# Performance work log

Measured on AMD Instinct MI355X. Metric: run time of the kernel, lower is better.

The kernel has to match this reference:

```python
"""One layer of a hybrid bidirectional encoder trunk (parallel head groups, Hymba-style),
applied with the same weights to two request groups.

Inputs:  x_prompt (BATCH, SEQ, D_MODEL), x_sample (DEC_BATCH, DEC_SEQ, D_MODEL),
         mem_prompt (BATCH, MEM_TOKENS, D_MODEL), mem_sample (DEC_BATCH, MEM_TOKENS, D_MODEL),
         plus layer weights stacked over DEPTH.
Outputs: (y_prompt (BATCH, SEQ, D_MODEL), y_sample (DEC_BATCH, DEC_SEQ, D_MODEL)).

Per layer:
  h = x + W_out [ NA(q_a,k_a,v_a) || DiffAttn(rope(q_b), rope(k_b), v_b) ],  [q_a..v_b] = RMSNorm(x) W_in
  h = h + MemCrossAttn(RMSNorm(h), RMSNorm(mem))
  h = h + SwiGLU(RMSNorm(h))
followed by one final RMSNorm.
"""
import math
import jax, jax.numpy as jnp
from jax import lax
import numpy as np

D_MODEL = 2048
BATCH = 2
SEQ = 16384
DEPTH = 1
DEC_BATCH = 4
DEC_SEQ = 4096

GRID_W = 64
NA_HEADS = 8
NA_HD = 128
NA_WIN_ROWS = 8
NA_WIN_COLS = 16
DIFF_HEADS = 8
DIFF_DK = 64
DIFF_DV = 2 * DIFF_DK
Q_BLOCK = 128
ROPE_THETA = 10000.0
MEM_TOKENS = 256
MEM_HEADS = 4
MEM_HD = D_MODEL // MEM_HEADS
D_FF = ((8 * D_MODEL // 3 + 255) // 256) * 256
NA_W = NA_HEADS * NA_HD
DIFF_QK_W = DIFF_HEADS * 2 * DIFF_DK
DIFF_V_W = DIFF_HEADS * DIFF_DV
MIX_W = NA_W + DIFF_V_W
IN_W = 3 * NA_W + 2 * DIFF_QK_W + DIFF_V_W
RMS_EPS = 1e-6
SUBLN_EPS = 1e-5


def rms_norm(x, g, eps=RMS_EPS):
    xf = x.astype(jnp.float32)
    y = xf * lax.rsqrt(jnp.mean(xf * xf, axis=-1, keepdims=True) + eps)
    return (y * g.astype(jnp.float32)).astype(x.dtype)


def rotary_tables(T):
    inv = 1.0 / (ROPE_THETA ** (jnp.arange(0, DIFF_DK, 2, dtype=jnp.float32) / DIFF_DK))
    ang = jnp.arange(T, dtype=jnp.float32)[:, None] * inv[None, :]
    ang = jnp.concatenate([ang, ang], axis=-1)
    return jnp.cos(ang), jnp.sin(ang)


def apply_rope(x, cos, sin):
    c = cos[None, :, None, None, :]
    s = sin[None, :, None, None, :]
    xf = x.astype(jnp.float32)
    x1, x2 = jnp.split(xf, 2, axis=-1)
    rot = jnp.concatenate([-x2, x1], axis=-1)
    return (xf * c + rot * s).astype(x.dtype)


def neighbourhood_attention(q, k, v, rpb):
    """2-D neighbourhood attention. q,k,v: (B, T, NA_HEADS, NA_HD); rpb: (NA_HEADS, 2*NA_WIN_ROWS-1, 2*NA_WIN_COLS-1)."""
    B, T = q.shape[0], q.shape[1]
    rows = T // GRID_W
    wr = min(NA_WIN_ROWS, rows)
    q4 = q.reshape(B, rows, GRID_W, NA_HEADS, NA_HD)
    k4 = k.reshape(B, rows, GRID_W, NA_HEADS, NA_HD)
    v4 = v.reshape(B, rows, GRID_W, NA_HEADS, NA_HD)
    col_start = np.clip(np.arange(GRID_W) - NA_WIN_COLS // 2, 0, GRID_W - NA_WIN_COLS)
    col_idx = col_start[:, None] + np.arange(NA_WIN_COLS)[None, :]
    dc_idx = col_idx - np.arange(GRID_W)[:, None] + (NA_WIN_COLS - 1)
    scale = NA_HD ** -0.5

    def row_block(r):
        rs = jnp.clip(r - wr // 2, 0, rows - wr)
        q_r = lax.dynamic_index_in_dim(q4, r, axis=1, keepdims=False)
        k_rows = lax.dynamic_slice_in_dim(k4, rs, wr, axis=1)
        v_rows = lax.dynamic_slice_in_dim(v4, rs, wr, axis=1)
        k_win = k_rows[:, :, col_idx]
        v_win = v_rows[:, :, col_idx]
        dr_idx = rs + jnp.arange(wr) - r + (NA_WIN_ROWS - 1)
        bias = rpb[:, dr_idx[None, :, None], dc_idx[:, None, :]]
        s = jnp.einsum('bchd,bicjhd->bhcij', q_r, k_win).astype(jnp.float32) * scale
        s = s + bias.astype(jnp.float32)[None]
        p = jax.nn.softmax(s.reshape(B, NA_HEADS, GRID_W, wr * NA_WIN_COLS), axis=-1)
        p = p.reshape(B, NA_HEADS, GRID_W, wr, NA_WIN_COLS).astype(v.dtype)
        return jnp.einsum('bhcij,bicjhd->bchd', p, v_win)

    out = lax.map(row_block, jnp.arange(rows, dtype=jnp.int32))
    return out.transpose(1, 0, 2, 3, 4).reshape(B, T, NA_W)


def differential_attention(q, k, v, lam, g_subln, lam_init):
    """q,k: (B, T, H, 2, DIFF_DK) (already rotated); v: (B, T, H, DIFF_DV)."""
    B, T = q.shape[0], q.shape[1]
    nblk = T // Q_BLOCK
    scale = DIFF_DK ** -0.5
    qb = q.reshape(B, nblk, Q_BLOCK, DIFF_HEADS, 2, DIFF_DK).transpose(1, 0, 2, 3, 4, 5)

    def q_block(qi):
        s = jnp.einsum('bqhsd,bkhsd->bhsqk', qi, k).astype(jnp.float32) * scale
        p = jax.nn.softmax(s, axis=-1)
        a = (p[:, :, 0] - lam * p[:, :, 1]).astype(v.dtype)
        return jnp.einsum('bhqk,bkhd->bqhd', a, v)

    o = lax.map(q_block, qb).transpose(1, 0, 2, 3, 4).reshape(B, T, DIFF_HEADS, DIFF_DV)
    o = rms_norm(o, g_subln, eps=SUBLN_EPS) * (1.0 - lam_init)
    return o.reshape(B, T, DIFF_V_W)


def memory_cross_attention(h, mem, g_x, g_mem, w_mq, w_mkv, w_mo):
    B, T = h.shape[0], h.shape[1]
    M = mem.shape[1]
    hn = rms_norm(h, g_x)
    mn = rms_norm(mem, g_mem)
    q = (hn @ w_mq).reshape(B, T, MEM_HEADS, MEM_HD)
    kv = mn @ w_mkv
    k = kv[..., :D_MODEL].reshape(B, M, MEM_HEADS, MEM_HD)
    v = kv[..., D_MODEL:].reshape(B, M, MEM_HEADS, MEM_HD)
    s = jnp.einsum('bqhd,bkhd->bhqk', q, k).astype(jnp.float32) * (MEM_HD ** -0.5)
    p = jax.nn.softmax(s, axis=-1).astype(v.dtype)
    o = jnp.einsum('bhqk,bkhd->bqhd', p, v).reshape(B, T, D_MODEL)
    return o @ w_mo


def swiglu_ffn(h, g_ffn, w_gate_up, w_down):
    hn = rms_norm(h, g_ffn)
    gu = hn @ w_gate_up
    gate, up = gu[..., :D_FF], gu[..., D_FF:]
    return (jax.nn.silu(gate) * up) @ w_down


def encoder_trunk(x, mem, g_mix, w_in, rpb, lam_q1, lam_k1, lam_q2, lam_k2, g_subln, w_out,
                  g_xattn, g_mem, w_mq, w_mkv, w_mo, g_ffn, w_gate_up, w_down, g_final):
    B, T = x.shape[0], x.shape[1]
    cos, sin = rotary_tables(T)
    splits = [NA_W, 2 * NA_W, 3 * NA_W, 3 * NA_W + DIFF_QK_W, 3 * NA_W + 2 * DIFF_QK_W]
    for l in range(DEPTH):
        lam_init = 0.8 - 0.6 * math.exp(-0.3 * l)
        xn = rms_norm(x, g_mix[l])
        proj = xn @ w_in[l]
        na_q, na_k, na_v, df_q, df_k, df_v = jnp.split(proj, splits, axis=-1)
        na_o = neighbourhood_attention(
            na_q.reshape(B, T, NA_HEADS, NA_HD),
            na_k.reshape(B, T, NA_HEADS, NA_HD),
            na_v.reshape(B, T, NA_HEADS, NA_HD), rpb[l])
        df_q = apply_rope(df_q.reshape(B, T, DIFF_HEADS, 2, DIFF_DK), cos, sin)
        df_k = apply_rope(df_k.reshape(B, T, DIFF_HEADS, 2, DIFF_DK), cos, sin)
        lam = (jnp.exp(jnp.sum(lam_q1[l].astype(jnp.float32) * lam_k1[l].astype(jnp.float32)))
               - jnp.exp(jnp.sum(lam_q2[l].astype(jnp.float32) * lam_k2[l].astype(jnp.float32)))
               + lam_init)
        df_o = differential_attention(df_q, df_k, df_v.reshape(B, T, DIFF_HEADS, DIFF_DV),
                                      lam, g_subln[l], lam_init)
        x = x + jnp.concatenate([na_o, df_o], axis=-1) @ w_out[l]
        x = x + memory_cross_attention(x, mem, g_xattn[l], g_mem[l], w_mq[l], w_mkv[l], w_mo[l])
        x = x + swiglu_ffn(x, g_ffn[l], w_gate_up[l], w_down[l])
    return rms_norm(x, g_final)


def setup_inputs(seed: int = 0) -> dict:
    key = jax.random.key(seed)
    ks = jax.random.split(key, 24)
    f32 = jnp.float32

    def w(k, shape, fan_in):
        return jax.random.normal(k, shape, f32) * (fan_in ** -0.5)

    def gain(k, shape):
        return 1.0 + 0.01 * jax.random.normal(k, shape, f32)

    return {
        "x_prompt": jax.random.normal(ks[0], (BATCH, SEQ, D_MODEL), f32),
        "x_sample": jax.random.normal(ks[1], (DEC_BATCH, DEC_SEQ, D_MODEL), f32),
        "mem_prompt": jax.random.normal(ks[2], (BATCH, MEM_TOKENS, D_MODEL), f32),
        "mem_sample": jax.random.normal(ks[3], (DEC_BATCH, MEM_TOKENS, D_MODEL), f32),
        "g_mix": gain(ks[4], (DEPTH, D_MODEL)),
        "w_in": w(ks[5], (DEPTH, D_MODEL, IN_W), D_MODEL),
        "rpb": 0.1 * jax.random.normal(ks[6], (DEPTH, NA_HEADS, 2 * NA_WIN_ROWS - 1, 2 * NA_WIN_COLS - 1), f32),
        "lam_q1": 0.1 * jax.random.normal(ks[7], (DEPTH, DIFF_DK), f32),
        "lam_k1": 0.1 * jax.random.normal(ks[8], (DEPTH, DIFF_DK), f32),
        "lam_q2": 0.1 * jax.random.normal(ks[9], (DEPTH, DIFF_DK), f32),
        "lam_k2": 0.1 * jax.random.normal(ks[10], (DEPTH, DIFF_DK), f32),
        "g_subln": gain(ks[11], (DEPTH, DIFF_DV)),
        "w_out": w(ks[12], (DEPTH, MIX_W, D_MODEL), MIX_W),
        "g_xattn": gain(ks[13], (DEPTH, D_MODEL)),
        "g_mem": gain(ks[14], (DEPTH, D_MODEL)),
        "w_mq": w(ks[15], (DEPTH, D_MODEL, D_MODEL), D_MODEL),
        "w_mkv": w(ks[16], (DEPTH, D_MODEL, 2 * D_MODEL), D_MODEL),
        "w_mo": w(ks[17], (DEPTH, D_MODEL, D_MODEL), D_MODEL),
        "g_ffn": gain(ks[18], (DEPTH, D_MODEL)),
        "w_gate_up": w(ks[19], (DEPTH, D_MODEL, 2 * D_FF), D_MODEL),
        "w_down": w(ks[20], (DEPTH, D_FF, D_MODEL), D_FF),
        "g_final": gain(ks[21], (D_MODEL,)),
    }


def reference(x_prompt, x_sample, mem_prompt, mem_sample, g_mix, w_in, rpb, lam_q1, lam_k1,
              lam_q2, lam_k2, g_subln, w_out, g_xattn, g_mem, w_mq, w_mkv, w_mo, g_ffn,
              w_gate_up, w_down, g_final):
    y_prompt = encoder_trunk(x_prompt, mem_prompt, g_mix, w_in, rpb, lam_q1, lam_k1, lam_q2, lam_k2,
                             g_subln, w_out, g_xattn, g_mem, w_mq, w_mkv, w_mo, g_ffn,
                             w_gate_up, w_down, g_final)
    y_sample = encoder_trunk(x_sample, mem_sample, g_mix, w_in, rpb, lam_q1, lam_k1, lam_q2, lam_k2,
                             g_subln, w_out, g_xattn, g_mem, w_mq, w_mkv, w_mo, g_ffn,
                             w_gate_up, w_down, g_final)
    return (y_prompt, y_sample)
```

## Files before the change

### kernel.hip

```cpp
#include <hip/hip_runtime.h>
#include <hip/hip_cooperative_groups.h>
#include <cstdio>
#include <cstdint>
namespace cg = cooperative_groups;

#ifndef MK_MULTI
#define MK_MULTI 0
#endif

#define LAS __attribute__((address_space(3)))
typedef unsigned short bf16_t;
typedef short bf16x8 __attribute__((ext_vector_type(8)));
typedef short s16x4 __attribute__((ext_vector_type(4)));
typedef float f32x2 __attribute__((ext_vector_type(2)));
typedef float f32x4 __attribute__((ext_vector_type(4)));
typedef float f32x16 __attribute__((ext_vector_type(16)));
typedef unsigned u32x2 __attribute__((ext_vector_type(2)));
typedef unsigned u32x4 __attribute__((ext_vector_type(4)));

constexpr int DM = 2048, TP = 16384, TS = 4096, NP = 2 * TP, NS = 4 * TS, MT = NP + NS;
constexpr int INW = 6144, DFF = 5632, NGU = 2 * DFF, MEMT = 256, NMEM = 6 * MEMT, NSW = 1024;
constexpr float RMS_EPS = 1e-6f, SUBLN_EPS = 1e-5f, LOG2E = 1.4426950408889634f;
constexpr float NA_QS = 0.08838834764831845f * LOG2E, DF_QS = 0.125f * LOG2E, MEM_QS = 0.04419417382415922f * LOG2E;
constexpr float LAM_INIT = 0.2f;

constexpr size_t MiB = 1u << 20;
constexpr size_t WS_SS = 0, WS_RS0 = 6 * MiB, WS_ROPE = 7 * MiB, WS_WIN = 11 * MiB, WS_WOUT = 35 * MiB, WS_WMQ = 43 * MiB, WS_WMO = 51 * MiB,
                 WS_WMKV = 59 * MiB, WS_WGU = 75 * MiB, WS_WDN = 119 * MiB, WS_MN = 141 * MiB, WS_KB = 147 * MiB, WS_VB = 153 * MiB,
                 WS_WQK = 159 * MiB, WS_WVO = 183 * MiB, WS_O1 = 207 * MiB, WS_XB = 239 * MiB, WS_BIG = 431 * MiB, WS_END = 1007 * MiB;
constexpr size_t WS_H1B = WS_BIG, WS_S = WS_BIG + 192 * MiB, WS_P = WS_BIG + 384 * MiB, WS_ACT = WS_BIG;

constexpr int LDS_BYTES = 147456, NTHREADS = 512;

__device__ __forceinline__ unsigned cvt_pk_bf16(float lo, float hi) { unsigned r; asm volatile("v_cvt_pk_bf16_f32 %0, %1, %2" : "=v"(r) : "v"(lo), "v"(hi)); return r; }
__device__ __forceinline__ unsigned f2bf(float f) { unsigned u = __builtin_bit_cast(unsigned, f); return (u + 0x7fffu + ((u >> 16) & 1u)) >> 16; }
__device__ __forceinline__ unsigned pk2(float lo, float hi) { return f2bf(lo) | (f2bf(hi) << 16); }
__device__ __forceinline__ float wave_sum(float v) {
#pragma unroll
    for (int o = 1; o < 64; o <<= 1) v += __shfl_xor(v, o);
    return v;
}
__device__ __forceinline__ float wave_max(float v) {
#pragma unroll
    for (int o = 1; o < 64; o <<= 1) v = fmaxf(v, __shfl_xor(v, o));
    return v;
}
__device__ __forceinline__ int tid_l() { int t = threadIdx.x; asm volatile("" : "+v"(t)); return t; }
__device__ __forceinline__ int batch_of_pm(int pm) { return pm < 128 ? (pm >> 6) : 2 + ((pm - 128) >> 4); }

namespace pg8 {
constexpr int BM = 256, BK = 64, HALF = 128, HTB = HALF * BK * 2, STAGE_BYTES = 8 * HTB, NXCD = 8, WGM = 8;
__host__ __device__ __forceinline__ int lds_byte(int r, int c) { const int st = (r >> 4) * 2 + (c >> 5), rr = r & 15, cc = c & 31, ob = rr * 64 + cc * 2; return st * 1024 + (ob ^ (((ob >> 9) & 1) << 5)); }
__host__ __device__ __forceinline__ void stage_rc(int b, int& R, int& C) { const int st = b / 1024, sb = b % 1024, swz = sb ^ (((sb >> 9) & 1) << 5); R = (st >> 1) * 16 + swz / 64; C = (st & 1) * 32 + (swz % 64) / 2; }
__host__ __device__ __forceinline__ int perm32(int rho) { const int n = rho >> 4, i = rho & 15; return 8 * (i >> 2) + 4 * n + (i & 3); }

struct Unit { int pm, pn, z; };

__device__ __forceinline__ void tile_decode(int wgid, int nM, int nN, int& pm, int& pn) {
    const int nwg = nM * nN;
    { const int q = nwg / NXCD, r = nwg % NXCD, xcd = wgid % NXCD, off = wgid / NXCD; wgid = (xcd < r ? xcd * (q + 1) : r * (q + 1) + (xcd - r) * q) + off; }
    const int nig = WGM * nN, gid = wgid / nig, fm = gid * WGM, gsz = (nM - fm) < WGM ? (nM - fm) : WGM;
    pm = fm + ((wgid % nig) % gsz); pn = (wgid % nig) / gsz;
}
struct Sched {
    const char *A0, *B0, *A1, *B1; int nM0, nN0, n0, nM1, n1; size_t tA, tB, bstride; int G, c;
    __device__ __forceinline__ bool next(int i, Unit& u) const {
        int L = i * G + c;
        if (L < n0) { tile_decode(L, nM0, nN0, u.pm, u.pn); u.z = 0; return true; }
        L -= n0; if (L < n1) { u.pm = L % nM1; u.pn = L / nM1; u.z = 1; return true; }
        return false;
    }
    __device__ __forceinline__ const char* abase(const Unit& u) const { return (u.z ? A1 : A0) + (size_t)u.pm * tA; }
    __device__ __forceinline__ const char* bbase(const Unit& u) const { return (u.z ? B1 : B0) + (size_t)u.pn * tB + (bstride ? (size_t)batch_of_pm(u.pm) * bstride : (size_t)0); }
};
struct PreSched {
    const char *Kb, *Vb, *Wmq, *Wmo; int G, c;
    __device__ __forceinline__ bool next(int i, Unit& u) const { const int L = i * G + c; if (L >= 384) return false; u.z = L / 8; const int t = L & 7; if (u.z < 24) { u.pm = 0; u.pn = t; } else { u.pm = t; u.pn = 0; } return true; }
    __device__ __forceinline__ const char* abase(const Unit& u) const { const int zz = u.z % 24, b = zz >> 2, h = zz & 3;
        return u.z < 24 ? Kb + ((size_t)(b * 256) * DM + h * 512) * 2 : Wmo + ((size_t)(u.pm * 256) * DM + h * 512) * 2; }
    __device__ __forceinline__ const char* bbase(const Unit& u) const { const int zz = u.z % 24, b = zz >> 2, h = zz & 3;
        return u.z < 24 ? Wmq + ((size_t)(u.pn * 256) * DM + h * 512) * 2 : Vb + ((size_t)(b * 256) * DM + h * 512) * 2; }
};

template <class Epi, class SchedT, bool ALIGN_EPI, bool SP2>
__device__ __forceinline__ void gemm_phase(LAS unsigned char* lds, const int K, const int ld, const SchedT& S, const Epi& E) {
    const int tid = tid_l(), wid = __builtin_amdgcn_readfirstlane(tid >> 6), lane = tid & 63, wr = wid >> 2, wc = wid & 3, fr = lane & 15, fq = lane >> 4;
    const int nt = K / BK;
    unsigned voffA[2], voffB[2];
#pragma unroll
    for (int i = 0; i < 2; ++i) { int R, C; stage_rc(tid * 16 + i * 8192, R, C); const int Rb = Epi::PERM ? ((R & ~31) + perm32(R & 31)) : R;
        voffA[i] = (unsigned)(R * ld + C) * 2u; voffB[i] = (unsigned)(Rb * ld + C) * 2u; }
    const size_t kstep = (size_t)(BK * 2);
    const size_t hstep = (size_t)HALF * ld * 2;
    const unsigned ldsw = (unsigned)wid * 1024u;
    const int aoff = lds_byte(wr * 64 + fr, fq * 8), boff = lds_byte(wc * 32 + fr, fq * 8);
#define PG8_SA(b, h) (((b) * 2 + (h)) * HTB)
#define PG8_SB(b, h) ((4 + (b) * 2 + (h)) * HTB)
#define PG8_STAGE(bufoff, gbase, voff) do { _Pragma("unroll") for (int _i = 0; _i < 2; ++_i) \
        __builtin_amdgcn_global_load_lds((const unsigned*)((const char*)(gbase) + (voff)[_i]), (LAS unsigned*)(lds + (bufoff) + ldsw + _i * 8192), 16, 0, 0); } while (0)
#define PG8_LDA(dst, b, h) do { _Pragma("unroll") for (int m = 0; m < 4; ++m) _Pragma("unroll") for (int k = 0; k < 2; ++k) dst[m][k] = *(const LAS bf16x8*)(lds + PG8_SA(b, h) + aoff + m * 2048 + k * 1024); } while (0)
#define PG8_LDB(dst, b, h) do { _Pragma("unroll") for (int n = 0; n < 2; ++n) _Pragma("unroll") for (int k = 0; k < 2; ++k) dst[n][k] = *(const LAS bf16x8*)(lds + PG8_SB(b, h) + boff + n * 2048 + k * 1024); } while (0)
#define PG8_MMA(ai, bj, At, Bt) do { __builtin_amdgcn_s_setprio(1); _Pragma("unroll") for (int m = 0; m < 4; ++m) _Pragma("unroll") for (int n = 0; n < 2; ++n) _Pragma("unroll") for (int k = 0; k < 2; ++k) \
        acc[ai][bj][m][n] = __builtin_amdgcn_mfma_f32_16x16x32_bf16(Bt[n][k], At[m][k], acc[ai][bj][m][n], 0, 0, 0); __builtin_amdgcn_s_setprio(0); } while (0)
#define PG8_WAIT_V(n) asm volatile("s_waitcnt vmcnt(" #n ")" ::: "memory")
#define PG8_WAIT_L(n) asm volatile("s_waitcnt lgkmcnt(" #n ")" ::: "memory")
#define PG8_BAR __builtin_amdgcn_s_barrier()
#define PG8_SCHED __builtin_amdgcn_sched_barrier(0)
    Unit cur, nxt; int ui = 0;
    if (!S.next(0, cur)) return;
    f32x4 acc[2][2][4][2];
#pragma unroll
    for (int a = 0; a < 2; ++a)
#pragma unroll
        for (int b = 0; b < 2; ++b)
#pragma unroll
            for (int m = 0; m < 4; ++m)
#pragma unroll
                for (int n = 0; n < 2; ++n) acc[a][b][m][n] = (f32x4){0.f, 0.f, 0.f, 0.f};
    bf16x8 At[4][2], B0[2][2], B1[2][2];
    const char* cA = S.abase(cur); const char* cB = S.bbase(cur);
    if constexpr (SP2) {
        PG8_STAGE(PG8_SB(0, 0), cB, voffB); PG8_STAGE(PG8_SB(0, 1), cB + hstep, voffB); PG8_STAGE(PG8_SA(0, 0), cA, voffA); PG8_STAGE(PG8_SA(0, 1), cA + hstep, voffA);
        if (wr == 1) PG8_BAR;
        PG8_WAIT_V(2); PG8_BAR;
        PG8_STAGE(PG8_SB(1, 0), cB + kstep, voffB); PG8_STAGE(PG8_SA(1, 0), cA + kstep, voffA); PG8_STAGE(PG8_SB(1, 1), cB + hstep + kstep, voffB);
        PG8_WAIT_V(6); PG8_BAR;
    } else {
        PG8_STAGE(PG8_SB(0, 0), cB, voffB); PG8_STAGE(PG8_SA(0, 0), cA, voffA); PG8_STAGE(PG8_SB(0, 1), cB + hstep, voffB); PG8_STAGE(PG8_SA(0, 1), cA + hstep, voffA);
        if (wr == 1) PG8_BAR;
        PG8_WAIT_V(4); PG8_BAR;
        PG8_STAGE(PG8_SB(1, 0), cB + kstep, voffB); PG8_STAGE(PG8_SA(1, 0), cA + kstep, voffA); PG8_STAGE(PG8_SB(1, 1), cB + hstep + kstep, voffB);
        PG8_WAIT_V(6); PG8_BAR;
    }
    for (;;) {
        const bool has_next = S.next(ui + 1, nxt);
        const char* nA = has_next ? S.abase(nxt) : cA; const char* nB = has_next ? S.bbase(nxt) : cB;
        for (int t = 0; t < nt; t += 2) {
            const bool last = (t == nt - 2);
            const char* a1 = cA + (size_t)(t + 1) * kstep;
            const char* a2 = last ? nA : cA + (size_t)(t + 2) * kstep; const char* b2 = last ? nB : cB + (size_t)(t + 2) * kstep;
            const char* a3 = a2 + kstep; const char* b3 = b2 + kstep;
            if constexpr (SP2) {
            PG8_LDB(B0, 0, 0); PG8_LDB(B1, 0, 1); PG8_SCHED; PG8_LDA(At, 0, 0); PG8_STAGE(PG8_SA(1, 1), a1 + hstep, voffA);
            PG8_WAIT_V(8); PG8_WAIT_L(0); PG8_BAR; PG8_MMA(0, 0, At, B0); PG8_MMA(0, 1, At, B1); PG8_BAR; PG8_SCHED;
            PG8_LDA(At, 0, 1); PG8_STAGE(PG8_SB(0, 0), b2, voffB); PG8_STAGE(PG8_SB(0, 1), b2 + hstep, voffB); PG8_STAGE(PG8_SA(0, 0), a2, voffA);
            PG8_WAIT_V(8); PG8_WAIT_L(0); PG8_BAR; PG8_MMA(1, 0, At, B0); PG8_MMA(1, 1, At, B1); PG8_BAR; PG8_SCHED;
            PG8_LDB(B0, 1, 0); PG8_LDB(B1, 1, 1); PG8_SCHED; PG8_LDA(At, 1, 0); PG8_STAGE(PG8_SA(0, 1), a2 + hstep, voffA);
            PG8_WAIT_V(8); PG8_WAIT_L(0); PG8_BAR; PG8_MMA(0, 0, At, B0); PG8_MMA(0, 1, At, B1); PG8_BAR; PG8_SCHED;
            PG8_LDA(At, 1, 1); PG8_STAGE(PG8_SB(1, 0), b3, voffB); PG8_STAGE(PG8_SB(1, 1), b3 + hstep, voffB); PG8_STAGE(PG8_SA(1, 0), a3, voffA);
            PG8_WAIT_V(8); PG8_WAIT_L(0); PG8_BAR; PG8_MMA(1, 0, At, B0); PG8_MMA(1, 1, At, B1); PG8_BAR; PG8_SCHED;
            } else {
            PG8_LDB(B0, 0, 0); PG8_SCHED; PG8_LDA(At, 0, 0); PG8_STAGE(PG8_SA(1, 1), a1 + hstep, voffA);
            PG8_WAIT_L(8); PG8_BAR; PG8_WAIT_L(0); PG8_MMA(0, 0, At, B0); PG8_BAR; PG8_SCHED;
            PG8_LDB(B1, 0, 1); PG8_STAGE(PG8_SB(0, 0), b2, voffB);
            PG8_BAR; PG8_WAIT_L(0); PG8_MMA(0, 1, At, B1); PG8_BAR;
            PG8_LDA(At, 0, 1); PG8_STAGE(PG8_SA(0, 0), a2, voffA);
            PG8_BAR; PG8_WAIT_L(0); PG8_MMA(1, 0, At, B0); PG8_BAR; PG8_SCHED;
            PG8_STAGE(PG8_SB(0, 1), b2 + hstep, voffB);
            PG8_WAIT_V(6); PG8_BAR; PG8_MMA(1, 1, At, B1); PG8_BAR;
            PG8_LDB(B0, 1, 0); PG8_SCHED; PG8_LDA(At, 1, 0); PG8_STAGE(PG8_SA(0, 1), a2 + hstep, voffA);
            PG8_WAIT_L(8); PG8_BAR; PG8_WAIT_L(0); PG8_MMA(0, 0, At, B0); PG8_BAR; PG8_SCHED;
            PG8_LDB(B1, 1, 1); PG8_STAGE(PG8_SB(1, 0), b3, voffB);
            PG8_BAR; PG8_WAIT_L(0); PG8_MMA(0, 1, At, B1); PG8_BAR;
            PG8_LDA(At, 1, 1); PG8_STAGE(PG8_SA(1, 0), a3, voffA);
            PG8_BAR; PG8_WAIT_L(0); PG8_MMA(1, 0, At, B0); PG8_BAR; PG8_SCHED;
            PG8_STAGE(PG8_SB(1, 1), b3 + hstep, voffB);
            PG8_WAIT_V(6); PG8_BAR; PG8_MMA(1, 1, At, B1); PG8_BAR;
            }
        }
        if constexpr (ALIGN_EPI) { if (wr == 0) PG8_BAR; }
        E(acc, cur, wr, wc, fr, fq);
        if (!has_next) break;
#pragma unroll
        for (int a = 0; a < 2; ++a)
#pragma unroll
            for (int b = 0; b < 2; ++b)
#pragma unroll
                for (int m = 0; m < 4; ++m)
#pragma unroll
                    for (int n = 0; n < 2; ++n) acc[a][b][m][n] = (f32x4){0.f, 0.f, 0.f, 0.f};
        cur = nxt; cA = nA; cB = nB; ++ui;
        if constexpr (ALIGN_EPI) { if (wr == 1) PG8_BAR; }
    }
    PG8_WAIT_V(0);
    if constexpr (!ALIGN_EPI) { if (wr == 0) PG8_BAR; }
    PG8_BAR;
#undef PG8_SA
#undef PG8_SB
#undef PG8_STAGE
#undef PG8_LDA
#undef PG8_LDB
#undef PG8_MMA
#undef PG8_WAIT_V
#undef PG8_WAIT_L
#undef PG8_BAR
#undef PG8_SCHED
}

typedef const f32x4 (&AccRef)[2][2][4][2];

__device__ __forceinline__ float row_rs(const float* ss, int row) {
    const f32x4* p = (const f32x4*)(ss + (size_t)row * 32); float s = 0.f;
#pragma unroll
    for (int i = 0; i < 8; ++i) { const f32x4 v = p[i]; s += (v[0] + v[1]) + (v[2] + v[3]); }
    return __builtin_amdgcn_rsqf(s * (1.0f / DM) + RMS_EPS);
}

struct EpiInProj {
    static constexpr bool PERM = true;
    bf16_t* proj; bf16_t* kb; bf16_t* vb; const float* rs0; const f32x2* rope;
    __device__ __forceinline__ void operator()(AccRef acc, const Unit& u, int wr, int wc, int fr, int fq) const {
        const int row0 = u.pm * BM + wr * 64 + fr;
        if (u.z == 1) {
            bf16_t* base = (u.pn < 8 ? kb : vb) + (u.pn & 7) * BM + wc * 32 + 8 * fq;
#pragma unroll
            for (int ai = 0; ai < 2; ++ai)
#pragma unroll
                for (int m = 0; m < 4; ++m) { bf16_t* rowp = base + (size_t)(row0 + ai * HALF + m * 16) * DM;
#pragma unroll
                    for (int bj = 0; bj < 2; ++bj) { const f32x4 v0 = acc[ai][bj][m][0], v1 = acc[ai][bj][m][1]; u32x4 w;
                        w.x = cvt_pk_bf16(v0[0], v0[1]); w.y = cvt_pk_bf16(v0[2], v0[3]); w.z = cvt_pk_bf16(v1[0], v1[1]); w.w = cvt_pk_bf16(v1[2], v1[3]);
                        *(u32x4*)(rowp + bj * HALF) = w; } }
            return;
        }
        const int pn = u.pn; const bool rp = (pn >= 12 && pn < 20);
        const float sc = pn < 4 ? NA_QS : ((pn >= 12 && pn < 16) ? DF_QS : 1.0f);
        if (!rp) {
            bf16_t* base = proj + pn * BM + wc * 32 + 8 * fq;
#pragma unroll
            for (int ai = 0; ai < 2; ++ai)
#pragma unroll
                for (int m = 0; m < 4; ++m) { const int row = row0 + ai * HALF + m * 16; const float rr = rs0[row] * sc; bf16_t* rowp = base + (size_t)row * INW;
#pragma unroll
                    for (int bj = 0; bj < 2; ++bj) { const f32x4 v0 = acc[ai][bj][m][0] * rr, v1 = acc[ai][bj][m][1] * rr; u32x4 w;
                        w.x = cvt_pk_bf16(v0[0], v0[1]); w.y = cvt_pk_bf16(v0[2], v0[3]); w.z = cvt_pk_bf16(v1[0], v1[1]); w.w = cvt_pk_bf16(v1[2], v1[3]);
                        *(u32x4*)(rowp + bj * HALF) = w; } }
        } else {
            const int dd0 = 16 * (wc & 1) + 4 * fq;
            bf16_t* base = proj + pn * BM + (wc >> 1) * 64 + dd0;
#pragma unroll
            for (int ai = 0; ai < 2; ++ai)
#pragma unroll
                for (int m = 0; m < 4; ++m) { const int row = row0 + ai * HALF + m * 16; const float rr = rs0[row] * sc; bf16_t* rowp = base + (size_t)row * INW;
                    const int t = row < NP ? (row & (TP - 1)) : (row & (TS - 1));
                    const f32x4 cs0 = *(const f32x4*)(rope + (size_t)t * 32 + dd0), cs1 = *(const f32x4*)(rope + (size_t)t * 32 + dd0 + 2);
#pragma unroll
                    for (int bj = 0; bj < 2; ++bj) { const f32x4 x1 = acc[ai][bj][m][0] * rr, x2 = acc[ai][bj][m][1] * rr;
                        const float a0 = x1[0] * cs0[0] - x2[0] * cs0[1], a1 = x1[1] * cs0[2] - x2[1] * cs0[3], a2 = x1[2] * cs1[0] - x2[2] * cs1[1], a3 = x1[3] * cs1[2] - x2[3] * cs1[3];
                        const float b0 = x2[0] * cs0[0] + x1[0] * cs0[1], b1 = x2[1] * cs0[2] + x1[1] * cs0[3], b2 = x2[2] * cs1[0] + x1[2] * cs1[1], b3 = x2[3] * cs1[2] + x1[3] * cs1[3];
                        u32x2 wa, wb; wa.x = cvt_pk_bf16(a0, a1); wa.y = cvt_pk_bf16(a2, a3); wb.x = cvt_pk_bf16(b0, b1); wb.y = cvt_pk_bf16(b2, b3);
                        *(u32x2*)(rowp + bj * HALF) = wa; *(u32x2*)(rowp + bj * HALF + 32) = wb; } }
        }
    }
};
struct EpiPre {
    static constexpr bool PERM = true;
    bf16_t* wqk; bf16_t* wvo;
    __device__ __forceinline__ void operator()(AccRef acc, const Unit& u, int wr, int wc, int fr, int fq) const {
        const int zz = u.z % 24, b = zz >> 2, h = zz & 3; bf16_t* base; int ldc; float sc;
        if (u.z < 24) { base = wqk + ((size_t)(b * 1024 + h * 256)) * DM + u.pn * BM; ldc = DM; sc = MEM_QS; }
        else { base = wvo + ((size_t)(b * 2048 + u.pm * BM)) * NSW + h * 256; ldc = NSW; sc = 1.0f; }
        base += wc * 32 + 8 * fq;
#pragma unroll
        for (int ai = 0; ai < 2; ++ai)
#pragma unroll
            for (int m = 0; m < 4; ++m) { bf16_t* rowp = base + (size_t)(wr * 64 + fr + ai * HALF + m * 16) * ldc;
#pragma unroll
                for (int bj = 0; bj < 2; ++bj) { const f32x4 v0 = acc[ai][bj][m][0] * sc, v1 = acc[ai][bj][m][1] * sc; u32x4 w;
                    w.x = cvt_pk_bf16(v0[0], v0[1]); w.y = cvt_pk_bf16(v0[2], v0[3]); w.z = cvt_pk_bf16(v1[0], v1[1]); w.w = cvt_pk_bf16(v1[2], v1[3]);
                    *(u32x4*)(rowp + bj * HALF) = w; } }
    }
};
struct EpiResid {
    static constexpr bool PERM = false;
    const float* base; float* out; bf16_t* ob; float* ss;
    __device__ __forceinline__ void operator()(AccRef acc, const Unit& u, int wr, int wc, int fr, int fq) const {
        const int col0 = u.pn * BM + wc * 32 + 4 * fq;
#pragma unroll
        for (int ai = 0; ai < 2; ++ai)
#pragma unroll
            for (int m = 0; m < 4; ++m) { const int row = u.pm * BM + ai * HALF + wr * 64 + m * 16 + fr; const size_t off = (size_t)row * DM + col0; float q = 0.f;
#pragma unroll
                for (int bj = 0; bj < 2; ++bj)
#pragma unroll
                    for (int n = 0; n < 2; ++n) { const size_t o2 = off + bj * HALF + n * 16; const f32x4 o = *(const f32x4*)(base + o2) + acc[ai][bj][m][n];
                        *(f32x4*)(out + o2) = o; q += (o[0] * o[0] + o[1] * o[1]) + (o[2] * o[2] + o[3] * o[3]);
                        if (ob) { u32x2 w; w.x = cvt_pk_bf16(o[0], o[1]); w.y = cvt_pk_bf16(o[2], o[3]); *(u32x2*)(ob + o2) = w; } }
                q += __shfl_xor(q, 16); q += __shfl_xor(q, 32);
                if (fq == 0) ss[(size_t)row * 32 + u.pn * 4 + wc] = q; }
    }
};
struct EpiX { static constexpr bool PERM = false; const float* xp; const float* xs; float* out; bf16_t* ob; float* ss;
    __device__ __forceinline__ void operator()(AccRef acc, const Unit& u, int wr, int wc, int fr, int fq) const {
        const float* base = (u.pm < NP / 256) ? xp : xs - (size_t)NP * DM; EpiResid E{base, out, ob, ss}; E(acc, u, wr, wc, fr, fq); } };
struct EpiS {
    static constexpr bool PERM = false;
    float* S; const float* ss;
    __device__ __forceinline__ void operator()(AccRef acc, const Unit& u, int wr, int wc, int fr, int fq) const {
        const int col0 = u.pn * BM + wc * 32 + 4 * fq;
#pragma unroll
        for (int ai = 0; ai < 2; ++ai)
#pragma unroll
            for (int m = 0; m < 4; ++m) { const int row = u.pm * BM + ai * HALF + wr * 64 + m * 16 + fr; const float rr = row_rs(ss, row); float* rowp = S + (size_t)row * NSW + col0;
#pragma unroll
                for (int bj = 0; bj < 2; ++bj)
#pragma unroll
                    for (int n = 0; n < 2; ++n) *(f32x4*)(rowp + bj * HALF + n * 16) = acc[ai][bj][m][n] * rr; }
    }
};
struct EpiGU {
    static constexpr bool PERM = true;
    bf16_t* act; const float* ss;
    __device__ __forceinline__ void operator()(AccRef acc, const Unit& u, int wr, int wc, int fr, int fq) const {
        bf16_t* base = act + u.pn * HALF + wc * 32 + 8 * fq;
#pragma unroll
        for (int ai = 0; ai < 2; ++ai)
#pragma unroll
            for (int m = 0; m < 4; ++m) { const int row = u.pm * BM + ai * HALF + wr * 64 + m * 16 + fr; const float rr = row_rs(ss, row); float o[8];
#pragma unroll
                for (int n = 0; n < 2; ++n)
#pragma unroll
                    for (int e = 0; e < 4; ++e) { const float g = acc[ai][0][m][n][e] * rr, up = acc[ai][1][m][n][e] * rr;
                        o[n * 4 + e] = g * __builtin_amdgcn_rcpf(1.0f + __builtin_amdgcn_exp2f(-g * LOG2E)) * up; }
                u32x4 w; w.x = cvt_pk_bf16(o[0], o[1]); w.y = cvt_pk_bf16(o[2], o[3]); w.z = cvt_pk_bf16(o[4], o[5]); w.w = cvt_pk_bf16(o[6], o[7]);
                *(u32x4*)(base + (size_t)row * DFF) = w; }
    }
};
}

namespace att {
#define SBAR() __builtin_amdgcn_sched_barrier(0)
constexpr float THR = 8.0f;
constexpr int SHM_V = 16384, SHM_K = 16384, OFF_K = 2 * SHM_V, OFF_WS = OFF_K + 2 * SHM_K, OFF_RPB = OFF_WS + 8 * 256, OFF_STG = OFF_RPB + 2048, OFF_END = OFF_STG + 8 * 8192;
__device__ __forceinline__ int crow(int r, int hi) { return (r & 3) + 8 * (r >> 2) + 4 * hi; }
#define KSWZ128(row, colB) ((row) * 256 + ((colB) ^ (((row) & 7) << 4)))
#define KSWZ64(row, colB) ((row) * 128 + ((colB) ^ ((((row) >> 1) & 7) << 4)))
__device__ __forceinline__ int v_st(int k, int c) { const int kk = (k & ~0xC) | ((k & 4) << 1) | ((k & 8) >> 1); return ((kk >> 3) * 4 + (c >> 5)) * 512 + ((kk & 7) * 32 + (c & 31)) * 2; }
__device__ __forceinline__ int v_rd_base(int lane) { return ((lane & 3) << 3) | (((lane >> 2) & 3) << 6) | (((lane >> 4) & 1) << 5) | (((lane >> 5) & 1) << 8); }
constexpr int v_rd_off(int d0, int ks, int half) { return d0 * 512 + ks * 4096 + half * 2048; }
template <int OFF> __device__ __forceinline__ s16x4 tr_read(int vb) { s16x4 r; asm volatile("ds_read_b64_tr_b16 %0, %1 offset:%2" : "=&v"(r) : "v"(vb), "i"(OFF) : "memory"); return r; }
template <int D0> __device__ __forceinline__ void pv_one(f32x16& od, int vb, bf16x8 pa0, bf16x8 pa1, bf16x8 pa2, bf16x8 pa3) {
    const s16x4 l0 = tr_read<v_rd_off(D0, 0, 0)>(vb), h0 = tr_read<v_rd_off(D0, 0, 1)>(vb), l1 = tr_read<v_rd_off(D0, 1, 0)>(vb), h1 = tr_read<v_rd_off(D0, 1, 1)>(vb);
    const s16x4 l2 = tr_read<v_rd_off(D0, 2, 0)>(vb), h2 = tr_read<v_rd_off(D0, 2, 1)>(vb), l3 = tr_read<v_rd_off(D0, 3, 0)>(vb), h3 = tr_read<v_rd_off(D0, 3, 1)>(vb);
    asm volatile("s_waitcnt lgkmcnt(0)" ::: "memory"); SBAR();
#define PK(L, H) (bf16x8){L[0], L[1], L[2], L[3], H[0], H[1], H[2], H[3]}
    od = __builtin_amdgcn_mfma_f32_32x32x16_bf16(pa0, PK(l0, h0), od, 0, 0, 0);
    od = __builtin_amdgcn_mfma_f32_32x32x16_bf16(pa1, PK(l1, h1), od, 0, 0, 0);
    od = __builtin_amdgcn_mfma_f32_32x32x16_bf16(pa2, PK(l2, h2), od, 0, 0, 0);
    od = __builtin_amdgcn_mfma_f32_32x32x16_bf16(pa3, PK(l3, h3), od, 0, 0, 0);
#undef PK
}
__device__ __forceinline__ void pv_all(f32x16* o, int vb, bf16x8 pa0, bf16x8 pa1, bf16x8 pa2, bf16x8 pa3) {
    pv_one<0>(o[0], vb, pa0, pa1, pa2, pa3); pv_one<1>(o[1], vb, pa0, pa1, pa2, pa3); pv_one<2>(o[2], vb, pa0, pa1, pa2, pa3); pv_one<3>(o[3], vb, pa0, pa1, pa2, pa3);
}
__device__ __forceinline__ void softmax_tile(f32x16& p0, f32x16& p1, float& m_reg, float& l_reg, float& alpha, bf16x8& pa0, bf16x8& pa1, bf16x8& pa2, bf16x8& pa3) {
    float pmax = p0[0];
#pragma unroll
    for (int r = 1; r < 16; ++r) pmax = fmaxf(pmax, p0[r]);
#pragma unroll
    for (int r = 0; r < 16; ++r) pmax = fmaxf(pmax, p1[r]);
    { auto rr = __builtin_amdgcn_permlane32_swap(__float_as_uint(pmax), __float_as_uint(pmax), false, false); pmax = fmaxf(__uint_as_float(rr[0]), __uint_as_float(rr[1])); }
    float mn;
    if (__builtin_expect(__all(pmax - m_reg <= THR), 1)) { mn = m_reg; alpha = 1.f; }
    else { mn = fmaxf(m_reg, pmax); alpha = __builtin_amdgcn_exp2f(m_reg - mn); m_reg = mn; }
#pragma unroll
    for (int r = 0; r < 16; ++r) { p0[r] = __builtin_amdgcn_exp2f(p0[r] - mn); p1[r] = __builtin_amdgcn_exp2f(p1[r] - mn); }
    float ps = 0.f;
#pragma unroll
    for (int r = 0; r < 16; ++r) ps += p0[r];
#pragma unroll
    for (int r = 0; r < 16; ++r) ps += p1[r];
    { auto rr = __builtin_amdgcn_permlane32_swap(__float_as_uint(ps), __float_as_uint(ps), false, false); ps = __uint_as_float(rr[0]) + __uint_as_float(rr[1]); }
    l_reg = l_reg * alpha + ps;
#define PK4(P, BASE, OUT) do { unsigned a0 = cvt_pk_bf16(P[BASE + 0], P[BASE + 1]), a1 = cvt_pk_bf16(P[BASE + 2], P[BASE + 3]);   \
    unsigned b0 = cvt_pk_bf16(P[BASE + 4], P[BASE + 5]), b1 = cvt_pk_bf16(P[BASE + 6], P[BASE + 7]);                              \
    auto r0 = __builtin_amdgcn_permlane32_swap(a0, b0, false, false); auto r1 = __builtin_amdgcn_permlane32_swap(a1, b1, false, false); \
    u32x4 w = {r0[0], r1[0], r0[1], r1[1]}; OUT = __builtin_bit_cast(bf16x8, w); } while (0)
    PK4(p0, 0, pa0); PK4(p0, 8, pa1); PK4(p1, 0, pa2); PK4(p1, 8, pa3);
#undef PK4
}
#define ATT_RESC(a) do { if (__any((a) < 1.f)) { if (hi == 0) al_l[r32] = (a); asm volatile("s_waitcnt lgkmcnt(0)" ::: "memory"); \
    _Pragma("unroll") for (int d = 0; d < 4; ++d) _Pragma("unroll") for (int r = 0; r < 16; ++r) o[d][r] *= al_l[crow(r, hi)]; } } while (0)

__device__ __forceinline__ void diff_unit(const bf16_t* __restrict__ proj, bf16_t* __restrict__ mix, float* __restrict__ o1s, const float* __restrict__ g_sub, float lam,
                                          int rowbase, int T, int h, int qb, char* lds) {
    const int tid = tid_l(), wid = tid >> 6, lane = tid & 63, r32 = lane & 31, hi = lane >> 5;
    char* V_lds = lds; char* K_lds = lds + OFF_K;
    float* wsf = (float*)(lds + OFF_WS) + wid * 64; float* li_l = wsf; float* al_l = wsf + 32;
    LAS unsigned char* ldsl = (LAS unsigned char*)lds; const int widu = __builtin_amdgcn_readfirstlane(wid);
    unsigned kgo, vgo[2];
    { const int X = wid * 1024 + lane * 16, krow = X >> 7, kcolB = (X & 127) ^ (((krow >> 1) & 7) << 4); kgo = (unsigned)(krow * INW * 2 + kcolB); }
#pragma unroll
    for (int i = 0; i < 2; ++i) { const int X = wid * 1024 + lane * 16 + i * 8192, sub = X >> 9, e = (X & 511) >> 1, kk = (sub >> 2) * 8 + (e >> 5), cc = (sub & 3) * 32 + (e & 31);
        const int k = (kk & ~0xC) | ((kk & 4) << 1) | ((kk & 8) >> 1); vgo[i] = (unsigned)((k * INW + cc) * 2); }
    const int vb0 = (int)(uintptr_t)V_lds + v_rd_base(lane);
    const int NT = T / 64; const int q0 = qb * 256;
    const bf16_t* Vh = proj + (size_t)rowbase * INW + 5120 + h * 128;
#pragma unroll 1
    for (int s = 0; s < 2; ++s) {
        const bf16_t* Kh = proj + (size_t)rowbase * INW + 4096 + h * 128 + s * 64;
        const bf16_t* Qw = proj + (size_t)(rowbase + q0 + wid * 32 + r32) * INW + 3072 + h * 128 + s * 64 + hi * 8;
        bf16x8 qr[4];
#pragma unroll
        for (int d0 = 0; d0 < 4; ++d0) qr[d0] = *(const bf16x8*)(Qw + d0 * 16);
        float m_reg = -1e30f, l_reg = 0.f; f32x16 o[4];
#pragma unroll
        for (int d = 0; d < 4; ++d) o[d] = f32x16{};
#define DDMA(j, b) do { const char* kt = (const char*)Kh + (size_t)(j) * (64 * INW * 2); const char* vt = (const char*)Vh + (size_t)(j) * (64 * INW * 2); \
        __builtin_amdgcn_global_load_lds((const unsigned*)(kt + kgo), (LAS unsigned*)(ldsl + OFF_K + (b) * SHM_K + widu * 1024), 16, 0, 0); \
        __builtin_amdgcn_global_load_lds((const unsigned*)(vt + vgo[0]), (LAS unsigned*)(ldsl + (b) * SHM_V + widu * 1024), 16, 0, 0); \
        __builtin_amdgcn_global_load_lds((const unsigned*)(vt + vgo[1]), (LAS unsigned*)(ldsl + (b) * SHM_V + widu * 1024 + 8192), 16, 0, 0); } while (0)
        DDMA(0, 0); asm volatile("s_waitcnt vmcnt(0)" ::: "memory"); __syncthreads();
#pragma unroll 1
        for (int j = 0; j < NT; ++j) {
            const int b = j & 1;
            if (j + 1 < NT) DDMA(j + 1, b ^ 1);
            f32x16 p0 = f32x16{}, p1 = f32x16{};
            const char* Ks = K_lds + b * SHM_K;
#pragma unroll
            for (int d0 = 0; d0 < 4; ++d0) { const int cb = (d0 * 16 + hi * 8) * 2;
                const bf16x8 b0 = *(const bf16x8*)(Ks + KSWZ64(r32, cb)); const bf16x8 b1 = *(const bf16x8*)(Ks + KSWZ64(32 + r32, cb));
                p0 = __builtin_amdgcn_mfma_f32_32x32x16_bf16(b0, qr[d0], p0, 0, 0, 0); p1 = __builtin_amdgcn_mfma_f32_32x32x16_bf16(b1, qr[d0], p1, 0, 0, 0); }
            float alpha; bf16x8 pa0, pa1, pa2, pa3;
            softmax_tile(p0, p1, m_reg, l_reg, alpha, pa0, pa1, pa2, pa3);
            ATT_RESC(alpha);
            pv_all(o, vb0 + b * SHM_V, pa0, pa1, pa2, pa3);
            asm volatile("s_waitcnt vmcnt(0)" ::: "memory");
            __syncthreads();
        }
#undef DDMA
        if (hi == 0) li_l[r32] = l_reg;
        asm volatile("s_waitcnt lgkmcnt(0)" ::: "memory");
        float rli[16];
#pragma unroll
        for (int r = 0; r < 16; ++r) rli[r] = __builtin_amdgcn_rcpf(li_l[crow(r, hi)]);
        f32x4* o1v = (f32x4*)o1s + tid * 16;
        if (s == 0) {
#pragma unroll
            for (int d = 0; d < 4; ++d)
#pragma unroll
                for (int r = 0; r < 16; r += 4) o1v[d * 4 + (r >> 2)] = (f32x4){o[d][r] * rli[r], o[d][r + 1] * rli[r + 1], o[d][r + 2] * rli[r + 2], o[d][r + 3] * rli[r + 3]};
        } else {
#pragma unroll
            for (int d = 0; d < 4; ++d)
#pragma unroll
                for (int r = 0; r < 16; r += 4) { const f32x4 t = o1v[d * 4 + (r >> 2)];
#pragma unroll
                    for (int e = 0; e < 4; ++e) o[d][r + e] = t[e] - lam * (o[d][r + e] * rli[r + e]); }
            float gs[4];
#pragma unroll
            for (int d = 0; d < 4; ++d) gs[d] = g_sub[d * 32 + r32] * (1.0f - LAM_INIT);
            bf16_t* stg = (bf16_t*)(lds + OFF_STG) + wid * 4096;
#pragma unroll
            for (int r = 0; r < 16; ++r) {
                float q = (o[0][r] * o[0][r] + o[1][r] * o[1][r]) + (o[2][r] * o[2][r] + o[3][r] * o[3][r]);
                q += __shfl_xor(q, 1); q += __shfl_xor(q, 2); q += __shfl_xor(q, 4); q += __shfl_xor(q, 8); q += __shfl_xor(q, 16);
                const float rn = __builtin_amdgcn_rsqf(q * (1.0f / 128.0f) + SUBLN_EPS);
#pragma unroll
                for (int d = 0; d < 4; ++d) stg[crow(r, hi) * 128 + d * 32 + r32] = (bf16_t)f2bf(o[d][r] * rn * gs[d]);
            }
            asm volatile("s_waitcnt lgkmcnt(0)" ::: "memory");
            bf16_t* gp = mix + (size_t)(rowbase + q0 + wid * 32 + (lane >> 4)) * DM + 1024 + h * 128 + (lane & 15) * 8;
#pragma unroll
            for (int i = 0; i < 8; ++i) { const u32x4 v = *(const u32x4*)(stg + (i * 4 + (lane >> 4)) * 128 + (lane & 15) * 8); *(u32x4*)gp = v; gp += 4 * DM; }
        }
    }
}

__device__ __forceinline__ void na_unit(const bf16_t* __restrict__ proj, bf16_t* __restrict__ mix, const float* __restrict__ rpb,
                                        int rowbase, int ROWS, int h, int rg, char* lds) {
    const int tid = tid_l(), wid = tid >> 6, lane = tid & 63, r32 = lane & 31, hi = lane >> 5;
    char* V_lds = lds; char* K_lds = lds + OFF_K;
    float* wsf = (float*)(lds + OFF_WS) + wid * 64; float* li_l = wsf; float* al_l = wsf + 32;
    float* rpbL = (float*)(lds + OFF_RPB);
    LAS unsigned char* ldsl = (LAS unsigned char*)lds; const int widu = __builtin_amdgcn_readfirstlane(wid);
    unsigned kgo[2], vgo[2];
#pragma unroll
    for (int i = 0; i < 2; ++i) { const int X = wid * 1024 + lane * 16 + i * 8192;
        { const int krow = X >> 8, kcolB = (X & 255) ^ ((krow & 7) << 4); kgo[i] = (unsigned)(krow * INW * 2 + kcolB); }
        { const int sub = X >> 9, e = (X & 511) >> 1, kk = (sub >> 2) * 8 + (e >> 5), cc = (sub & 3) * 32 + (e & 31); const int k = (kk & ~0xC) | ((kk & 4) << 1) | ((kk & 8) >> 1); vgo[i] = (unsigned)((k * INW + cc) * 2); } }
    const int vb0 = (int)(uintptr_t)V_lds + v_rd_base(lane);
    const int r0 = rg * 4, rq = r0 + (wid >> 1), c = 32 * (wid & 1) + r32;
    const int rsw = min(max(rq - 4, 0), ROWS - 8), cs = min(max(c - 8, 0), 48);
    const int klo = min(max(r0 - 4, 0), ROWS - 8), khi = min(max(r0 + 3 - 4, 0), ROWS - 8) + 8;
    for (int i = tid; i < 465; i += NTHREADS) rpbL[i] = rpb[h * 465 + i] * LOG2E;
    const bf16_t* Kh = proj + (size_t)rowbase * INW + 1024 + h * 128;
    const bf16_t* Vh = proj + (size_t)rowbase * INW + 2048 + h * 128;
    const bf16_t* Qw = proj + (size_t)(rowbase + rq * 64 + c) * INW + h * 128 + hi * 8;
    bf16x8 qr[8];
#pragma unroll
    for (int d0 = 0; d0 < 8; ++d0) qr[d0] = *(const bf16x8*)(Qw + d0 * 16);
    float m_reg = -1e30f, l_reg = 0.f; f32x16 o[4];
#pragma unroll
    for (int d = 0; d < 4; ++d) o[d] = f32x16{};
#define NDMA(kr, b) do { const char* kt = (const char*)Kh + (size_t)(kr) * (64 * INW * 2); const char* vt = (const char*)Vh + (size_t)(kr) * (64 * INW * 2); \
        __builtin_amdgcn_global_load_lds((const unsigned*)(kt + kgo[0]), (LAS unsigned*)(ldsl + OFF_K + (b) * SHM_K + widu * 1024), 16, 0, 0); \
        __builtin_amdgcn_global_load_lds((const unsigned*)(kt + kgo[1]), (LAS unsigned*)(ldsl + OFF_K + (b) * SHM_K + widu * 1024 + 8192), 16, 0, 0); \
        __builtin_amdgcn_global_load_lds((const unsigned*)(vt + vgo[0]), (LAS unsigned*)(ldsl + (b) * SHM_V + widu * 1024), 16, 0, 0); \
        __builtin_amdgcn_global_load_lds((const unsigned*)(vt + vgo[1]), (LAS unsigned*)(ldsl + (b) * SHM_V + widu * 1024 + 8192), 16, 0, 0); } while (0)
    NDMA(klo, 0); asm volatile("s_waitcnt vmcnt(0)" ::: "memory"); __syncthreads();
#pragma unroll 1
    for (int kr = klo; kr < khi; ++kr) {
        const int b = (kr - klo) & 1;
        if (kr + 1 < khi) NDMA(kr + 1, b ^ 1);
        if (kr >= rsw && kr < rsw + 8) {
            f32x16 p0 = f32x16{}, p1 = f32x16{};
            const char* Ks = K_lds + b * SHM_K;
#pragma unroll
            for (int d0 = 0; d0 < 8; ++d0) { const int cb = (d0 * 16 + hi * 8) * 2;
                const bf16x8 b0 = *(const bf16x8*)(Ks + KSWZ128(r32, cb)); const bf16x8 b1 = *(const bf16x8*)(Ks + KSWZ128(32 + r32, cb));
                p0 = __builtin_amdgcn_mfma_f32_32x32x16_bf16(b0, qr[d0], p0, 0, 0, 0); p1 = __builtin_amdgcn_mfma_f32_32x32x16_bf16(b1, qr[d0], p1, 0, 0, 0); }
            const float* brow = rpbL + (kr - rq + 7) * 31;
#pragma unroll
            for (int r = 0; r < 16; ++r) {
                const int kc = crow(r, hi), kc2 = kc + 32;
                const int i0 = min(max(kc - c + 15, 0), 30), i1 = min(max(kc2 - c + 15, 0), 30);
                const float b0 = brow[i0], b1 = brow[i1];
                p0[r] = ((unsigned)(kc - cs) < 16u) ? p0[r] + b0 : -1e30f;
                p1[r] = ((unsigned)(kc2 - cs) < 16u) ? p1[r] + b1 : -1e30f;
            }
            float alpha; bf16x8 pa0, pa1, pa2, pa3;
            softmax_tile(p0, p1, m_reg, l_reg, alpha, pa0, pa1, pa2, pa3);
            ATT_RESC(alpha);
            pv_all(o, vb0 + b * SHM_V, pa0, pa1, pa2, pa3);
        }
        asm volatile("s_waitcnt vmcnt(0)" ::: "memory");
        __syncthreads();
    }
#undef NDMA
    if (hi == 0) li_l[r32] = l_reg;
    asm volatile("s_waitcnt lgkmcnt(0)" ::: "memory");
    bf16_t* stg = (bf16_t*)(lds + OFF_STG) + wid * 4096;
#pragma unroll
    for (int r = 0; r < 16; ++r) { const float rl = __builtin_amdgcn_rcpf(li_l[crow(r, hi)]);
#pragma unroll
        for (int d = 0; d < 4; ++d) stg[crow(r, hi) * 128 + d * 32 + r32] = (bf16_t)f2bf(o[d][r] * rl); }
    asm volatile("s_waitcnt lgkmcnt(0)" ::: "memory");
    bf16_t* gp = mix + (size_t)(rowbase + rq * 64 + 32 * (wid & 1) + (lane >> 4)) * DM + h * 128 + (lane & 15) * 8;
#pragma unroll
    for (int i = 0; i < 8; ++i) { const u32x4 v = *(const u32x4*)(stg + (i * 4 + (lane >> 4)) * 128 + (lane & 15) * 8); *(u32x4*)gp = v; gp += 4 * DM; }
    __syncthreads();
}
#undef SBAR
}

template <int MODE> __device__ __forceinline__ int dest_row(int n) {
    if (MODE == 1) { if (n < 3072 || n >= 5120) return n; const int d = n & 63, blk = n & ~63, nn = d >> 5, dd = d & 31; return blk + 32 * (dd >> 4) + 8 * ((dd >> 2) & 3) + 4 * nn + (dd & 3); }
    if (MODE == 2) { if (n < DFF) return 256 * (n >> 7) + (n & 127); const int n2 = n - DFF; return 256 * (n2 >> 7) + 128 + (n2 & 127); }
    return n;
}
template <int MODE> __device__ __forceinline__ void p0_transpose_item(const float* __restrict__ W, int K, int N, bf16_t* __restrict__ WT, const float* __restrict__ gain, LAS float* scr, int item, int lane) {
    const int nblk = N / 32, kb = item / nblk, nb = item % nblk, k0 = 64 * kb, n0 = 32 * nb;
#pragma unroll 8
    for (int i = 0; i < 32; ++i) { const int kk = 2 * i + (lane >> 5); const float g = gain ? gain[k0 + kk] : 1.0f; scr[kk * 33 + (lane & 31)] = W[(size_t)(k0 + kk) * N + n0 + (lane & 31)] * g; }
    asm volatile("s_waitcnt lgkmcnt(0)" ::: "memory");
    const int c = lane & 7;
#pragma unroll
    for (int j = 0; j < 4; ++j) { const int n = (lane >> 3) + 8 * j; const LAS float* s = scr + (8 * c) * 33 + n;
        u32x4 o; o.x = pk2(s[0 * 33], s[1 * 33]); o.y = pk2(s[2 * 33], s[3 * 33]); o.z = pk2(s[4 * 33], s[5 * 33]); o.w = pk2(s[6 * 33], s[7 * 33]);
        *(u32x4*)(WT + (size_t)dest_row<MODE>(n0 + n) * K + k0 + 8 * c) = o; }
    asm volatile("s_waitcnt lgkmcnt(0)" ::: "memory");
}
__device__ __forceinline__ float row_ssq(const float* xrow, int lane, f32x4 (&v)[8]) {
    const f32x4* xr = (const f32x4*)xrow + lane; float s = 0.f;
#pragma unroll
    for (int j = 0; j < 8; ++j) { v[j] = xr[64 * j]; s += (v[j][0] * v[j][0] + v[j][1] * v[j][1]) + (v[j][2] * v[j][2] + v[j][3] * v[j][3]); }
    return wave_sum(s);
}
__device__ __forceinline__ void sincos_d(double x, double& sn, double& cs) {
    const double k = __builtin_rint(x * 0.6366197723675814); const double r0 = __builtin_fma(-k, 1.5707963267948966, x); const double r = __builtin_fma(-k, 6.123233995736766e-17, r0);
    const double r2 = r * r;
    double s = -1.0 / 1307674368000.0; s = s * r2 + 1.0 / 6227020800.0; s = s * r2 - 1.0 / 39916800.0; s = s * r2 + 1.0 / 362880.0; s = s * r2 - 1.0 / 5040.0; s = s * r2 + 1.0 / 120.0; s = s * r2 - 1.0 / 6.0; s = s * r2 * r + r;
    double c = 1.0 / 20922789888000.0; c = c * r2 - 1.0 / 87178291200.0; c = c * r2 + 1.0 / 479001600.0; c = c * r2 - 1.0 / 3628800.0; c = c * r2 + 1.0 / 40320.0; c = c * r2 - 1.0 / 720.0; c = c * r2 + 1.0 / 24.0; c = c * r2 - 0.5; c = c * r2 + 1.0;
    const int q = ((int)k) & 3;
    sn = (q == 0) ? s : (q == 1) ? c : (q == 2) ? -s : -c;
    cs = (q == 0) ? c : (q == 1) ? -s : (q == 2) ? -c : s;
}

struct Args { const float* in[22]; float* out; unsigned char* ws; int ph_lo, ph_hi; };
constexpr int NPHASE = 10;

__global__ void __launch_bounds__(NTHREADS, 2) fwd_kernel(Args a) {
    extern __shared__ __attribute__((aligned(16))) unsigned char lds[];
    LAS unsigned char* ldsl = (LAS unsigned char*)lds;
    const int G = gridDim.x, bx = blockIdx.x, vcu = (G % 8 == 0) ? (bx % 8) * (G / 8) + bx / 8 : bx;
#define x_p (ap->in[0])
#define x_s (ap->in[1])
#define mem_p (ap->in[2])
#define mem_s (ap->in[3])
#define g_mix (ap->in[4])
#define w_in (ap->in[5])
#define rpb (ap->in[6])
#define lam_q1 (ap->in[7])
#define lam_k1 (ap->in[8])
#define lam_q2 (ap->in[9])
#define lam_k2 (ap->in[10])
#define g_subln (ap->in[11])
#define w_out (ap->in[12])
#define g_xattn (ap->in[13])
#define g_mem (ap->in[14])
#define w_mq (ap->in[15])
#define w_mkv (ap->in[16])
#define w_mo (ap->in[17])
#define g_ffn (ap->in[18])
#define w_gu (ap->in[19])
#define w_dn (ap->in[20])
#define g_final (ap->in[21])
#define out (ap->out)
#define WSP() const __attribute__((address_space(4))) Args* ap = (const __attribute__((address_space(4))) Args*)__builtin_amdgcn_kernarg_segment_ptr(); asm volatile("" : "+s"(ap)); unsigned char* ws = ap->ws
#define SS ((float*)(ws + WS_SS))
#define RS0 ((float*)(ws + WS_RS0))
#define ROPE ((f32x2*)(ws + WS_ROPE))
#define WIN ((bf16_t*)(ws + WS_WIN))
#define WOUT ((bf16_t*)(ws + WS_WOUT))
#define WMQ ((bf16_t*)(ws + WS_WMQ))
#define WMO ((bf16_t*)(ws + WS_WMO))
#define WMKV ((bf16_t*)(ws + WS_WMKV))
#define WGU ((bf16_t*)(ws + WS_WGU))
#define WDN ((bf16_t*)(ws + WS_WDN))
#define MN ((bf16_t*)(ws + WS_MN))
#define KB ((bf16_t*)(ws + WS_KB))
#define VB ((bf16_t*)(ws + WS_VB))
#define WQK ((bf16_t*)(ws + WS_WQK))
#define WVO ((bf16_t*)(ws + WS_WVO))
#define O1S ((float*)(ws + WS_O1))
#define XB ((bf16_t*)(ws + WS_XB))
#define PROJ ((bf16_t*)(ws + WS_BIG))
#define H1B ((bf16_t*)(ws + WS_H1B))
#define SB ((float*)(ws + WS_S))
#define PB ((bf16_t*)(ws + WS_P))
#define ACT ((bf16_t*)(ws + WS_ACT))
#define MIX XB
#define H2B XB
    const int lo = a.ph_lo, hi_ph = a.ph_hi;
#ifdef ONLY_PHASE
#define IN(k) ((k) == ONLY_PHASE && lo <= (k) && (k) < hi_ph)
#else
#define IN(k) (lo <= (k) && (k) < hi_ph)
#endif
#define SEAM(k) do { if (IN(k) && IN((k) + 1)) cg::this_grid().sync(); } while (0)
    const int NGW = G * 8;
#define TIDS() const int tid = tid_l(), lane = tid & 63, wave = __builtin_amdgcn_readfirstlane(tid >> 6), gw = vcu * 8 + wave; (void)lane; (void)gw

    if (IN(0)) { WSP(); TIDS();
        LAS float* scr = (LAS float*)(ldsl + wave * 16384);
        constexpr int I0 = (DM / 64) * (INW / 32), I1 = (DM / 64) * (DM / 32), I2 = I1, I3 = (DM / 64) * (4096 / 32), I4 = (DM / 64) * (NGU / 32), I5 = (DFF / 64) * (DM / 32);
        constexpr int NIT = I0 + I1 + I2 + I3 + I4 + I5;
        for (int it = gw; it < NIT; it += NGW) {
            int r = it;
            if (r < I0) { p0_transpose_item<1>(w_in, DM, INW, WIN, g_mix, scr, r, lane); continue; } r -= I0;
            if (r < I1) { p0_transpose_item<0>(w_out, DM, DM, WOUT, nullptr, scr, r, lane); continue; } r -= I1;
            if (r < I2) { p0_transpose_item<0>(w_mo, DM, DM, WMO, nullptr, scr, r, lane); continue; } r -= I2;
            if (r < I3) { p0_transpose_item<0>(w_mkv, DM, 4096, WMKV, nullptr, scr, r, lane); continue; } r -= I3;
            if (r < I4) { p0_transpose_item<2>(w_gu, DM, NGU, WGU, g_ffn, scr, r, lane); continue; } r -= I4;
            p0_transpose_item<0>(w_dn, DFF, DM, WDN, nullptr, scr, r, lane);
        }
        for (int k = gw; k < DM; k += NGW) { const float g = g_xattn[k]; const f32x4* src = (const f32x4*)(w_mq + (size_t)k * DM) + lane; u32x2* dst = (u32x2*)(WMQ + (size_t)k * DM) + lane;
#pragma unroll
            for (int j = 0; j < 8; ++j) { const f32x4 v = src[64 * j] * g; u32x2 w; w.x = pk2(v[0], v[1]); w.y = pk2(v[2], v[3]); dst[64 * j] = w; } }
        for (int m = gw; m < MT; m += NGW) { const float* xr = m < NP ? x_p + (size_t)m * DM : x_s + (size_t)(m - NP) * DM; f32x4 v[8];
            const float s = row_ssq(xr, lane, v); if (lane == 0) RS0[m] = 1.0f / sqrtf(s * (1.0f / DM) + RMS_EPS);
            u32x2* dst = (u32x2*)(XB + (size_t)m * DM) + lane;
#pragma unroll
            for (int j = 0; j < 8; ++j) { u32x2 w; w.x = pk2(v[j][0], v[j][1]); w.y = pk2(v[j][2], v[j][3]); dst[64 * j] = w; } }
        for (int m = gw; m < NMEM; m += NGW) { const float* xr = m < 512 ? mem_p + (size_t)m * DM : mem_s + (size_t)(m - 512) * DM; f32x4 v[8];
            const float s = row_ssq(xr, lane, v); const float rr = 1.0f / sqrtf(s * (1.0f / DM) + RMS_EPS);
            u32x2* dst = (u32x2*)(MN + (size_t)m * DM) + lane; const f32x4* gp = (const f32x4*)g_mem + lane;
#pragma unroll
            for (int j = 0; j < 8; ++j) { const f32x4 g = gp[64 * j]; u32x2 w; w.x = pk2(v[j][0] * rr * g[0], v[j][1] * rr * g[1]); w.y = pk2(v[j][2] * rr * g[2], v[j][3] * rr * g[3]); dst[64 * j] = w; } }
        for (int e = vcu * NTHREADS + tid; e < TP * 32; e += G * NTHREADS) { const int t = e >> 5, dd = e & 31;
            double pw = 1.0; for (int i = 0; i < dd; ++i) pw *= 1.333521432163324;
            const float inv = 1.0f / (float)pw; const float ang = (float)t * inv; double sn, cs; sincos_d((double)ang, sn, cs);
            ROPE[e] = (f32x2){(float)cs, (float)sn}; }
    }
    SEAM(0);

    if (IN(1)) { WSP();
        pg8::Sched S{(const char*)XB, (const char*)WIN, (const char*)MN, (const char*)WMKV, MT / 256, INW / 256, (MT / 256) * (INW / 256), NMEM / 256, (NMEM / 256) * 16,
                     (size_t)256 * DM * 2, (size_t)256 * DM * 2, 0, G, bx};
        pg8::EpiInProj E{PROJ, KB, VB, RS0, ROPE};
        pg8::gemm_phase<pg8::EpiInProj, pg8::Sched, true, true>(ldsl, DM, DM, S, E);
    }
    SEAM(1);

    if (IN(2)) { WSP(); TIDS();
#if !defined(P2_PART) || P2_PART == 1
        { pg8::PreSched S{(const char*)KB, (const char*)VB, (const char*)WMQ, (const char*)WMO, G, bx}; pg8::EpiPre E{WQK, WVO};
          pg8::gemm_phase<pg8::EpiPre, pg8::PreSched, true, true>(ldsl, 512, DM, S, E); }
#endif
        __syncthreads();
#if !defined(P2_PART) || P2_PART == 2
        for (int id = vcu; id < 1024 + 512; id += G) {
            const bool pr = id < 1024; const int i2 = pr ? id : id - 1024;
            const int rg = pr ? (i2 & 63) : (i2 & 15), h = pr ? ((i2 >> 6) & 7) : ((i2 >> 4) & 7), b = pr ? (i2 >> 9) : (i2 >> 7);
            att::na_unit(PROJ, MIX, rpb, pr ? b * TP : NP + b * TS, pr ? TP / 64 : TS / 64, h, rg, (char*)lds);
        }
#endif
#if !defined(P2_PART) || P2_PART == 3
        float lam;
        { const float a1 = wave_sum(lam_q1[lane] * lam_k1[lane]), a2 = wave_sum(lam_q2[lane] * lam_k2[lane]); lam = __expf(a1) - __expf(a2) + LAM_INIT; }
        float* o1s = O1S + (size_t)bx * 64 * NTHREADS;
        for (int id = vcu; id < 1024 + 512; id += G) {
            const bool pr = id < 1024; const int i2 = pr ? id : id - 1024;
            const int qb = pr ? (i2 & 63) : (i2 & 15), bh = pr ? (i2 >> 6) : (i2 >> 4);
            att::diff_unit(PROJ, MIX, o1s, g_subln, lam, pr ? (bh >> 3) * TP : NP + (bh >> 3) * TS, pr ? TP : TS, bh & 7, qb, (char*)lds);
        }
#endif
    }
    SEAM(2);

    if (IN(3)) { WSP();
        pg8::Sched S{(const char*)MIX, (const char*)WOUT, nullptr, nullptr, MT / 256, DM / 256, (MT / 256) * (DM / 256), 1, 0, (size_t)256 * DM * 2, (size_t)256 * DM * 2, 0, G, bx};
        pg8::EpiX E{x_p, x_s, out, H1B, SS};
        pg8::gemm_phase<pg8::EpiX, pg8::Sched, true, true>(ldsl, DM, DM, S, E);
    }
    SEAM(3);

    if (IN(4)) { WSP();
        pg8::Sched S{(const char*)H1B, (const char*)WQK, nullptr, nullptr, MT / 256, NSW / 256, (MT / 256) * (NSW / 256), 1, 0, (size_t)256 * DM * 2, (size_t)256 * DM * 2, (size_t)NSW * DM * 2, G, bx};
        pg8::EpiS E{SB, SS};
        pg8::gemm_phase<pg8::EpiS, pg8::Sched, true, true>(ldsl, DM, DM, S, E);
    }
    SEAM(4);

    if (IN(5)) { WSP(); TIDS();
        for (int m = gw; m < MT; m += NGW) {
            const f32x4* sp = (const f32x4*)(SB + (size_t)m * NSW) + lane; u32x2* pp = (u32x2*)(PB + (size_t)m * NSW) + lane;
#pragma unroll
            for (int hh = 0; hh < 4; ++hh) { f32x4 v = sp[64 * hh]; const float mx = wave_max(fmaxf(fmaxf(v[0], v[1]), fmaxf(v[2], v[3])));
                v[0] = __builtin_amdgcn_exp2f(v[0] - mx); v[1] = __builtin_amdgcn_exp2f(v[1] - mx); v[2] = __builtin_amdgcn_exp2f(v[2] - mx); v[3] = __builtin_amdgcn_exp2f(v[3] - mx);
                const float rl = 1.0f / wave_sum((v[0] + v[1]) + (v[2] + v[3]));
                u32x2 w; w.x = pk2(v[0] * rl, v[1] * rl); w.y = pk2(v[2] * rl, v[3] * rl); pp[64 * hh] = w; }
        }
    }
    SEAM(5);

    if (IN(6)) { WSP();
        pg8::Sched S{(const char*)PB, (const char*)WVO, nullptr, nullptr, MT / 256, DM / 256, (MT / 256) * (DM / 256), 1, 0, (size_t)256 * NSW * 2, (size_t)256 * NSW * 2, (size_t)DM * NSW * 2, G, bx};
        pg8::EpiResid E{out, out, H2B, SS};
        pg8::gemm_phase<pg8::EpiResid, pg8::Sched, true, true>(ldsl, NSW, NSW, S, E);
    }
    SEAM(6);

    if (IN(7)) { WSP();
        pg8::Sched S{(const char*)H2B, (const char*)WGU, nullptr, nullptr, MT / 256, NGU / 256, (MT / 256) * (NGU / 256), 1, 0, (size_t)256 * DM * 2, (size_t)256 * DM * 2, 0, G, bx};
        pg8::EpiGU E{ACT, SS};
        pg8::gemm_phase<pg8::EpiGU, pg8::Sched, true, true>(ldsl, DM, DM, S, E);
    }
    SEAM(7);

    if (IN(8)) { WSP();
        pg8::Sched S{(const char*)ACT, (const char*)WDN, nullptr, nullptr, MT / 256, DM / 256, (MT / 256) * (DM / 256), 1, 0, (size_t)256 * DFF * 2, (size_t)256 * DFF * 2, 0, G, bx};
        pg8::EpiResid E{out, out, nullptr, SS};
        pg8::gemm_phase<pg8::EpiResid, pg8::Sched, true, true>(ldsl, DFF, DFF, S, E);
    }
    SEAM(8);

    if (IN(9)) { WSP(); TIDS();
        for (int m = gw; m < MT; m += NGW) {
            const float rr = pg8::row_rs(SS, m); f32x4* op = (f32x4*)(out + (size_t)m * DM) + lane; const f32x4* gp = (const f32x4*)g_final + lane;
#pragma unroll
            for (int j = 0; j < 8; ++j) { const f32x4 v = op[64 * j], g = gp[64 * j]; op[64 * j] = v * rr * g; }
        }
    }
#undef IN
#undef SEAM
#undef TIDS
}
#undef x_p
#undef x_s
#undef mem_p
#undef mem_s
#undef g_mix
#undef w_in
#undef rpb
#undef lam_q1
#undef lam_k1
#undef lam_q2
#undef lam_k2
#undef g_subln
#undef w_out
#undef g_xattn
#undef g_mem
#undef w_mq
#undef w_mkv
#undef w_mo
#undef g_ffn
#undef w_gu
#undef w_dn
#undef g_final
#undef out
#undef WSP
#undef SS
#undef RS0
#undef ROPE
#undef WIN
#undef WOUT
#undef WMQ
#undef WMO
#undef WMKV
#undef WGU
#undef WDN
#undef MN
#undef KB
#undef VB
#undef WQK
#undef WVO
#undef O1S
#undef XB
#undef PROJ
#undef H1B
#undef SB
#undef PB
#undef ACT
#undef MIX
#undef H2B


extern "C" void kernel_launch(void* const* d_in, const int* in_sizes, int n_in, void* d_out, int out_size, void* d_ws, size_t ws_size, hipStream_t stream) {
    static int grid = 0;
    if (grid == 0) {
        if (n_in != 22 || out_size != MT * DM || ws_size < WS_END) { fprintf(stderr, "kernel_launch: unexpected shapes (n_in %d, out %d, ws %zu); nothing launched\n", n_in, out_size, ws_size); grid = -1; return; }
        int dev = 0, cus = 0, per_cu = 0;
        (void)hipGetDevice(&dev); (void)hipDeviceGetAttribute(&cus, hipDeviceAttributeMultiprocessorCount, dev);
        if (hipFuncSetAttribute((const void*)fwd_kernel, hipFuncAttributeMaxDynamicSharedMemorySize, LDS_BYTES) != hipSuccess) { fprintf(stderr, "kernel_launch: hipFuncSetAttribute failed\n"); grid = -1; return; }
        if (hipOccupancyMaxActiveBlocksPerMultiprocessor(&per_cu, (const void*)fwd_kernel, NTHREADS, LDS_BYTES) != hipSuccess || per_cu < 1) per_cu = 1;
        (void)hipGetLastError();
        grid = cus * per_cu;
    }
    if (grid < 0) return;
    Args a{};
    for (int i = 0; i < 22; ++i) a.in[i] = (const float*)d_in[i];
    a.out = (float*)d_out; a.ws = (unsigned char*)d_ws;
#if MK_MULTI
    for (int p = 0; p < NPHASE; ++p) { a.ph_lo = p; a.ph_hi = p + 1; hipLaunchKernelGGL(fwd_kernel, dim3(grid), dim3(NTHREADS), LDS_BYTES, stream, a); }
#else
    a.ph_lo = 0; a.ph_hi = NPHASE;
    void* args[] = {&a};
    hipError_t e = hipLaunchCooperativeKernel((const void*)fwd_kernel, dim3(grid), dim3(NTHREADS), args, LDS_BYTES, stream);
    if (e != hipSuccess) fprintf(stderr, "cooperative launch failed: %s (grid %d)\n", hipGetErrorString(e), grid);
#endif
}
```

Measured before the change: 10.91 ms.

## Keep residual stream in bf16, custom grid barrier, deeper diff-attention K/V prefetch

```diff
diff --git a/kernel.hip b/kernel.hip
--- a/kernel.hip
+++ b/kernel.hip
@@ -28,6 +28,7 @@
 constexpr size_t WS_SS = 0, WS_RS0 = 6 * MiB, WS_ROPE = 7 * MiB, WS_WIN = 11 * MiB, WS_WOUT = 35 * MiB, WS_WMQ = 43 * MiB, WS_WMO = 51 * MiB,
                  WS_WMKV = 59 * MiB, WS_WGU = 75 * MiB, WS_WDN = 119 * MiB, WS_MN = 141 * MiB, WS_KB = 147 * MiB, WS_VB = 153 * MiB,
                  WS_WQK = 159 * MiB, WS_WVO = 183 * MiB, WS_O1 = 207 * MiB, WS_XB = 239 * MiB, WS_BIG = 431 * MiB, WS_END = 1007 * MiB;
+constexpr size_t WS_BAR = 6 * MiB + 512 * 1024;
 constexpr size_t WS_H1B = WS_BIG, WS_S = WS_BIG + 192 * MiB, WS_P = WS_BIG + 384 * MiB, WS_ACT = WS_BIG;
 
 constexpr int LDS_BYTES = 147456, NTHREADS = 512;
@@ -45,7 +46,21 @@
     for (int o = 1; o < 64; o <<= 1) v = fmaxf(v, __shfl_xor(v, o));
     return v;
 }
-__device__ __forceinline__ int tid_l() { int t = threadIdx.x; asm volatile("" : "+v"(t)); return t; }
+__device__ __forceinline__ int tid_l(int widk) { int t; asm volatile("v_mbcnt_lo_u32_b32 %0, -1, 0\n\tv_mbcnt_hi_u32_b32 %0, -1, %0\n\tv_or_b32 %0, %1, %0" : "=&v"(t) : "s"(widk << 6)); return t; }
+__device__ __forceinline__ void grid_barrier(unsigned* ctr, unsigned target, int tid) {
+    asm volatile("s_waitcnt vmcnt(0) lgkmcnt(0)" ::: "memory");
+    __syncthreads();
+    if (tid == 0) {
+        __builtin_amdgcn_fence(__ATOMIC_RELEASE, "agent");
+        asm volatile("s_waitcnt vmcnt(0)" ::: "memory");
+        (void)__hip_atomic_fetch_add(ctr, 1u, __ATOMIC_RELAXED, __HIP_MEMORY_SCOPE_AGENT);
+        unsigned spins = 0;
+        while (__hip_atomic_load(ctr, __ATOMIC_RELAXED, __HIP_MEMORY_SCOPE_AGENT) < target && ++spins < (1u << 22)) __builtin_amdgcn_s_sleep(2);
+        __builtin_amdgcn_fence(__ATOMIC_ACQUIRE, "agent");
+        asm volatile("s_waitcnt vmcnt(0)" ::: "memory");
+    }
+    __syncthreads();
+}
 __device__ __forceinline__ int batch_of_pm(int pm) { return pm < 128 ? (pm >> 6) : 2 + ((pm - 128) >> 4); }
 
 namespace pg8 {
@@ -83,8 +98,8 @@
 };
 
 template <class Epi, class SchedT, bool ALIGN_EPI, bool SP2>
-__device__ __forceinline__ void gemm_phase(LAS unsigned char* lds, const int K, const int ld, const SchedT& S, const Epi& E) {
-    const int tid = tid_l(), wid = __builtin_amdgcn_readfirstlane(tid >> 6), lane = tid & 63, wr = wid >> 2, wc = wid & 3, fr = lane & 15, fq = lane >> 4;
+__device__ __forceinline__ void gemm_phase(LAS unsigned char* lds, const int widk, const int K, const int ld, const SchedT& S, const Epi& E) {
+    const int tid = tid_l(widk), wid = __builtin_amdgcn_readfirstlane(tid >> 6), lane = tid & 63, wr = wid >> 2, wc = wid & 3, fr = lane & 15, fq = lane >> 4;
     const int nt = K / BK;
     unsigned voffA[2], voffB[2];
 #pragma unroll
@@ -271,28 +286,36 @@
                     *(u32x4*)(rowp + bj * HALF) = w; } }
     }
 };
+__device__ __forceinline__ float row_rs4(const float* ss, int row, int fq) {
+    const f32x4* p = (const f32x4*)(ss + (size_t)row * 32 + fq * 8); const f32x4 a = p[0], b = p[1];
+    float s = ((a[0] + a[1]) + (a[2] + a[3])) + ((b[0] + b[1]) + (b[2] + b[3]));
+    s += __shfl_xor(s, 16); s += __shfl_xor(s, 32);
+    return __builtin_amdgcn_rsqf(s * (1.0f / DM) + RMS_EPS);
+}
 struct EpiResid {
     static constexpr bool PERM = false;
-    const float* base; float* out; bf16_t* ob; float* ss;
+    const float* basef; const bf16_t* baseb; bf16_t* ob; int ldo; float* ss;
     __device__ __forceinline__ void operator()(AccRef acc, const Unit& u, int wr, int wc, int fr, int fq) const {
         const int col0 = u.pn * BM + wc * 32 + 4 * fq;
 #pragma unroll
         for (int ai = 0; ai < 2; ++ai)
 #pragma unroll
-            for (int m = 0; m < 4; ++m) { const int row = u.pm * BM + ai * HALF + wr * 64 + m * 16 + fr; const size_t off = (size_t)row * DM + col0; float q = 0.f;
+            for (int m = 0; m < 4; ++m) { const int row = u.pm * BM + ai * HALF + wr * 64 + m * 16 + fr; const size_t off = (size_t)row * DM + col0; bf16_t* orow = ob + (size_t)row * ldo + col0; float q = 0.f;
 #pragma unroll
                 for (int bj = 0; bj < 2; ++bj)
 #pragma unroll
-                    for (int n = 0; n < 2; ++n) { const size_t o2 = off + bj * HALF + n * 16; const f32x4 o = *(const f32x4*)(base + o2) + acc[ai][bj][m][n];
-                        *(f32x4*)(out + o2) = o; q += (o[0] * o[0] + o[1] * o[1]) + (o[2] * o[2] + o[3] * o[3]);
-                        if (ob) { u32x2 w; w.x = cvt_pk_bf16(o[0], o[1]); w.y = cvt_pk_bf16(o[2], o[3]); *(u32x2*)(ob + o2) = w; } }
+                    for (int n = 0; n < 2; ++n) { const int o2 = bj * HALF + n * 16; f32x4 bv;
+                        if (baseb) { const u32x2 w = *(const u32x2*)(baseb + off + o2); bv = (f32x4){__uint_as_float(w.x << 16), __uint_as_float(w.x & 0xffff0000u), __uint_as_float(w.y << 16), __uint_as_float(w.y & 0xffff0000u)}; }
+                        else bv = *(const f32x4*)(basef + off + o2);
+                        const f32x4 o = bv + acc[ai][bj][m][n]; q += (o[0] * o[0] + o[1] * o[1]) + (o[2] * o[2] + o[3] * o[3]);
+                        u32x2 w2; w2.x = cvt_pk_bf16(o[0], o[1]); w2.y = cvt_pk_bf16(o[2], o[3]); *(u32x2*)(orow + o2) = w2; }
                 q += __shfl_xor(q, 16); q += __shfl_xor(q, 32);
                 if (fq == 0) ss[(size_t)row * 32 + u.pn * 4 + wc] = q; }
     }
 };
-struct EpiX { static constexpr bool PERM = false; const float* xp; const float* xs; float* out; bf16_t* ob; float* ss;
+struct EpiX { static constexpr bool PERM = false; const float* xp; const float* xs; bf16_t* ob; float* ss;
     __device__ __forceinline__ void operator()(AccRef acc, const Unit& u, int wr, int wc, int fr, int fq) const {
-        const float* base = (u.pm < NP / 256) ? xp : xs - (size_t)NP * DM; EpiResid E{base, out, ob, ss}; E(acc, u, wr, wc, fr, fq); } };
+        const float* base = (u.pm < NP / 256) ? xp : xs - (size_t)NP * DM; EpiResid E{base, nullptr, ob, DM, ss}; E(acc, u, wr, wc, fr, fq); } };
 struct EpiS {
     static constexpr bool PERM = false;
     float* S; const float* ss;
@@ -301,7 +324,7 @@
 #pragma unroll
         for (int ai = 0; ai < 2; ++ai)
 #pragma unroll
-            for (int m = 0; m < 4; ++m) { const int row = u.pm * BM + ai * HALF + wr * 64 + m * 16 + fr; const float rr = row_rs(ss, row); float* rowp = S + (size_t)row * NSW + col0;
+            for (int m = 0; m < 4; ++m) { const int row = u.pm * BM + ai * HALF + wr * 64 + m * 16 + fr; const float rr = row_rs4(ss, row, fq); float* rowp = S + (size_t)row * NSW + col0;
 #pragma unroll
                 for (int bj = 0; bj < 2; ++bj)
 #pragma unroll
@@ -316,7 +339,7 @@
 #pragma unroll
         for (int ai = 0; ai < 2; ++ai)
 #pragma unroll
-            for (int m = 0; m < 4; ++m) { const int row = u.pm * BM + ai * HALF + wr * 64 + m * 16 + fr; const float rr = row_rs(ss, row); float o[8];
+            for (int m = 0; m < 4; ++m) { const int row = u.pm * BM + ai * HALF + wr * 64 + m * 16 + fr; const float rr = row_rs4(ss, row, fq); float o[8];
 #pragma unroll
                 for (int n = 0; n < 2; ++n)
 #pragma unroll
@@ -332,6 +355,10 @@
 #define SBAR() __builtin_amdgcn_sched_barrier(0)
 constexpr float THR = 8.0f;
 constexpr int SHM_V = 16384, SHM_K = 16384, OFF_K = 2 * SHM_V, OFF_WS = OFF_K + 2 * SHM_K, OFF_RPB = OFF_WS + 8 * 256, OFF_STG = OFF_RPB + 2048, OFF_END = OFF_STG + 8 * 8192;
+constexpr int DF_R = 5, DF_D = 4;
+constexpr int DF_K = DF_R * SHM_V, DF_KSZ = 8192, DF_WS = DF_K + DF_R * DF_KSZ, DF_STG = 0  , DF_END = DF_WS + 8 * 256;
+static_assert(8 * 8192 <= DF_K, "output stage fits inside the V ring");
+static_assert(DF_END <= 147456 && OFF_END <= 147456, "attention LDS maps fit the dynamic LDS allocation");
 __device__ __forceinline__ int crow(int r, int hi) { return (r & 3) + 8 * (r >> 2) + 4 * hi; }
 #define KSWZ128(row, colB) ((row) * 256 + ((colB) ^ (((row) & 7) << 4)))
 #define KSWZ64(row, colB) ((row) * 128 + ((colB) ^ ((((row) >> 1) & 7) << 4)))
@@ -350,6 +377,24 @@
     od = __builtin_amdgcn_mfma_f32_32x32x16_bf16(pa3, PK(l3, h3), od, 0, 0, 0);
 #undef PK
 }
+template <int D0> __device__ __forceinline__ void pv_rd(s16x4 (&L)[4], s16x4 (&H)[4], int vb) {
+    L[0] = tr_read<v_rd_off(D0, 0, 0)>(vb); H[0] = tr_read<v_rd_off(D0, 0, 1)>(vb); L[1] = tr_read<v_rd_off(D0, 1, 0)>(vb); H[1] = tr_read<v_rd_off(D0, 1, 1)>(vb);
+    L[2] = tr_read<v_rd_off(D0, 2, 0)>(vb); H[2] = tr_read<v_rd_off(D0, 2, 1)>(vb); L[3] = tr_read<v_rd_off(D0, 3, 0)>(vb); H[3] = tr_read<v_rd_off(D0, 3, 1)>(vb);
+}
+#define PV_PK(L, H) (bf16x8){L[0], L[1], L[2], L[3], H[0], H[1], H[2], H[3]}
+#define PV_MMA(od, L, H) do { od = __builtin_amdgcn_mfma_f32_32x32x16_bf16(pa0, PV_PK(L[0], H[0]), od, 0, 0, 0); od = __builtin_amdgcn_mfma_f32_32x32x16_bf16(pa1, PV_PK(L[1], H[1]), od, 0, 0, 0); \
+    od = __builtin_amdgcn_mfma_f32_32x32x16_bf16(pa2, PV_PK(L[2], H[2]), od, 0, 0, 0); od = __builtin_amdgcn_mfma_f32_32x32x16_bf16(pa3, PV_PK(L[3], H[3]), od, 0, 0, 0); } while (0)
+__device__ __forceinline__ void pv_all_pre(f32x16* o, f32x16& lsum, int vb, bf16x8 pa0, bf16x8 pa1, bf16x8 pa2, bf16x8 pa3) {
+    const bf16x8 ones = (bf16x8){16256, 16256, 16256, 16256, 16256, 16256, 16256, 16256};
+    s16x4 L0[4], H0[4], L1[4], H1[4], L2[4], H2[4], L3[4], H3[4];
+    pv_rd<0>(L0, H0, vb); pv_rd<1>(L1, H1, vb);
+    asm volatile("s_waitcnt lgkmcnt(8)" ::: "memory"); SBAR(); PV_MMA(o[0], L0, H0); lsum = __builtin_amdgcn_mfma_f32_32x32x16_bf16(pa0, ones, lsum, 0, 0, 0); SBAR();
+    pv_rd<2>(L2, H2, vb);
+    asm volatile("s_waitcnt lgkmcnt(8)" ::: "memory"); SBAR(); PV_MMA(o[1], L1, H1); lsum = __builtin_amdgcn_mfma_f32_32x32x16_bf16(pa1, ones, lsum, 0, 0, 0); SBAR();
+    pv_rd<3>(L3, H3, vb);
+    asm volatile("s_waitcnt lgkmcnt(8)" ::: "memory"); SBAR(); PV_MMA(o[2], L2, H2); lsum = __builtin_amdgcn_mfma_f32_32x32x16_bf16(pa2, ones, lsum, 0, 0, 0); SBAR();
+    asm volatile("s_waitcnt lgkmcnt(0)" ::: "memory"); SBAR(); PV_MMA(o[3], L3, H3); lsum = __builtin_amdgcn_mfma_f32_32x32x16_bf16(pa3, ones, lsum, 0, 0, 0); SBAR();
+}
 __device__ __forceinline__ void pv_all(f32x16* o, int vb, bf16x8 pa0, bf16x8 pa1, bf16x8 pa2, bf16x8 pa3) {
     pv_one<0>(o[0], vb, pa0, pa1, pa2, pa3); pv_one<1>(o[1], vb, pa0, pa1, pa2, pa3); pv_one<2>(o[2], vb, pa0, pa1, pa2, pa3); pv_one<3>(o[3], vb, pa0, pa1, pa2, pa3);
 }
@@ -379,14 +424,39 @@
     PK4(p0, 0, pa0); PK4(p0, 8, pa1); PK4(p1, 0, pa2); PK4(p1, 8, pa3);
 #undef PK4
 }
+__device__ __forceinline__ void softmax_rel(f32x16& p0, f32x16& p1, float& m_reg, f32x16& negm, float& alpha, bool first, bf16x8& pa0, bf16x8& pa1, bf16x8& pa2, bf16x8& pa3) {
+    float pmax = p0[0];
+#pragma unroll
+    for (int r = 1; r < 16; ++r) pmax = fmaxf(pmax, p0[r]);
+#pragma unroll
+    for (int r = 0; r < 16; ++r) pmax = fmaxf(pmax, p1[r]);
+    { auto rr = __builtin_amdgcn_permlane32_swap(__float_as_uint(pmax), __float_as_uint(pmax), false, false); pmax = fmaxf(__uint_as_float(rr[0]), __uint_as_float(rr[1])); }
+    alpha = 1.f;
+    if (__builtin_expect(first || !__all(pmax <= THR), 0)) {
+        const float dl = first ? pmax : fmaxf(pmax, 0.f);
+        m_reg += dl; alpha = first ? 1.f : __builtin_amdgcn_exp2f(-dl);
+#pragma unroll
+        for (int r = 0; r < 16; ++r) { p0[r] -= dl; p1[r] -= dl; negm[r] = -m_reg; }
+    }
+#pragma unroll
+    for (int r = 0; r < 16; ++r) { p0[r] = __builtin_amdgcn_exp2f(p0[r]); p1[r] = __builtin_amdgcn_exp2f(p1[r]); }
+#define PK4(P, BASE, OUT) do { unsigned a0 = cvt_pk_bf16(P[BASE + 0], P[BASE + 1]), a1 = cvt_pk_bf16(P[BASE + 2], P[BASE + 3]);   \
+    unsigned b0 = cvt_pk_bf16(P[BASE + 4], P[BASE + 5]), b1 = cvt_pk_bf16(P[BASE + 6], P[BASE + 7]);                              \
+    auto r0 = __builtin_amdgcn_permlane32_swap(a0, b0, false, false); auto r1 = __builtin_amdgcn_permlane32_swap(a1, b1, false, false); \
+    u32x4 w = {r0[0], r1[0], r0[1], r1[1]}; OUT = __builtin_bit_cast(bf16x8, w); } while (0)
+    PK4(p0, 0, pa0); PK4(p0, 8, pa1); PK4(p1, 0, pa2); PK4(p1, 8, pa3);
+#undef PK4
+}
+#define ATT_RESC2(a) do { if (__any((a) < 1.f)) { if (hi == 0) al_l[r32] = (a); asm volatile("s_waitcnt lgkmcnt(0)" ::: "memory"); \
+    _Pragma("unroll") for (int r = 0; r < 16; ++r) { const float f_ = al_l[crow(r, hi)]; o[0][r] *= f_; o[1][r] *= f_; o[2][r] *= f_; o[3][r] *= f_; lsum[r] *= f_; } } } while (0)
 #define ATT_RESC(a) do { if (__any((a) < 1.f)) { if (hi == 0) al_l[r32] = (a); asm volatile("s_waitcnt lgkmcnt(0)" ::: "memory"); \
     _Pragma("unroll") for (int d = 0; d < 4; ++d) _Pragma("unroll") for (int r = 0; r < 16; ++r) o[d][r] *= al_l[crow(r, hi)]; } } while (0)
 
 __device__ __forceinline__ void diff_unit(const bf16_t* __restrict__ proj, bf16_t* __restrict__ mix, float* __restrict__ o1s, const float* __restrict__ g_sub, float lam,
-                                          int rowbase, int T, int h, int qb, char* lds) {
-    const int tid = tid_l(), wid = tid >> 6, lane = tid & 63, r32 = lane & 31, hi = lane >> 5;
-    char* V_lds = lds; char* K_lds = lds + OFF_K;
-    float* wsf = (float*)(lds + OFF_WS) + wid * 64; float* li_l = wsf; float* al_l = wsf + 32;
+                                          int rowbase, int T, int h, int qb, char* lds, int widk) {
+    const int tid = tid_l(widk), wid = tid >> 6, lane = tid & 63, r32 = lane & 31, hi = lane >> 5;
+    char* V_lds = lds; char* K_lds = lds + DF_K;
+    float* wsf = (float*)(lds + DF_WS) + wid * 64; float* li_l = wsf; float* al_l = wsf + 32;
     LAS unsigned char* ldsl = (LAS unsigned char*)lds; const int widu = __builtin_amdgcn_readfirstlane(wid);
     unsigned kgo, vgo[2];
     { const int X = wid * 1024 + lane * 16, krow = X >> 7, kcolB = (X & 127) ^ (((krow >> 1) & 7) << 4); kgo = (unsigned)(krow * INW * 2 + kcolB); }
@@ -396,45 +466,53 @@
     const int vb0 = (int)(uintptr_t)V_lds + v_rd_base(lane);
     const int NT = T / 64; const int q0 = qb * 256;
     const bf16_t* Vh = proj + (size_t)rowbase * INW + 5120 + h * 128;
+#define BAR() do { asm volatile("" ::: "memory"); __builtin_amdgcn_s_barrier(); asm volatile("" ::: "memory"); } while (0)
 #pragma unroll 1
     for (int s = 0; s < 2; ++s) {
         const bf16_t* Kh = proj + (size_t)rowbase * INW + 4096 + h * 128 + s * 64;
-        const bf16_t* Qw = proj + (size_t)(rowbase + q0 + wid * 32 + r32) * INW + 3072 + h * 128 + s * 64 + hi * 8;
+        const unsigned qoff = ((unsigned)(rowbase + q0 + wid * 32 + r32) * INW + 3072 + h * 128 + s * 64 + hi * 8) * 2u;
         bf16x8 qr[4];
 #pragma unroll
-        for (int d0 = 0; d0 < 4; ++d0) qr[d0] = *(const bf16x8*)(Qw + d0 * 16);
-        float m_reg = -1e30f, l_reg = 0.f; f32x16 o[4];
+        for (int d0 = 0; d0 < 4; ++d0) qr[d0] = *(const bf16x8*)((const char*)proj + qoff + d0 * 32);
+        float m_reg = 0.f; f32x16 o[4], lsum = f32x16{}, negm = f32x16{};
 #pragma unroll
         for (int d = 0; d < 4; ++d) o[d] = f32x16{};
 #define DDMA(j, b) do { const char* kt = (const char*)Kh + (size_t)(j) * (64 * INW * 2); const char* vt = (const char*)Vh + (size_t)(j) * (64 * INW * 2); \
-        __builtin_amdgcn_global_load_lds((const unsigned*)(kt + kgo), (LAS unsigned*)(ldsl + OFF_K + (b) * SHM_K + widu * 1024), 16, 0, 0); \
+        __builtin_amdgcn_global_load_lds((const unsigned*)(kt + kgo), (LAS unsigned*)(ldsl + DF_K + (b) * DF_KSZ + widu * 1024), 16, 0, 0); \
         __builtin_amdgcn_global_load_lds((const unsigned*)(vt + vgo[0]), (LAS unsigned*)(ldsl + (b) * SHM_V + widu * 1024), 16, 0, 0); \
         __builtin_amdgcn_global_load_lds((const unsigned*)(vt + vgo[1]), (LAS unsigned*)(ldsl + (b) * SHM_V + widu * 1024 + 8192), 16, 0, 0); } while (0)
-        DDMA(0, 0); asm volatile("s_waitcnt vmcnt(0)" ::: "memory"); __syncthreads();
+#pragma unroll
+        for (int t = 0; t < DF_D; ++t) DDMA(t, t);
+        asm volatile("s_waitcnt vmcnt(%0)" :: "n"(3 * (DF_D - 1)) : "memory"); BAR();
+        bf16x8 kf[8];
+#define KLOAD(slot) do { const char* Ks_ = K_lds + (slot) * DF_KSZ; _Pragma("unroll") for (int d0 = 0; d0 < 4; ++d0) { const int cb = (d0 * 16 + hi * 8) * 2; \
+            kf[2 * d0] = *(const bf16x8*)(Ks_ + KSWZ64(r32, cb)); kf[2 * d0 + 1] = *(const bf16x8*)(Ks_ + KSWZ64(32 + r32, cb)); } } while (0)
+        int bsl = 0;
 #pragma unroll 1
         for (int j = 0; j < NT; ++j) {
-            const int b = j & 1;
-            if (j + 1 < NT) DDMA(j + 1, b ^ 1);
-            f32x16 p0 = f32x16{}, p1 = f32x16{};
-            const char* Ks = K_lds + b * SHM_K;
-#pragma unroll
-            for (int d0 = 0; d0 < 4; ++d0) { const int cb = (d0 * 16 + hi * 8) * 2;
-                const bf16x8 b0 = *(const bf16x8*)(Ks + KSWZ64(r32, cb)); const bf16x8 b1 = *(const bf16x8*)(Ks + KSWZ64(32 + r32, cb));
-                p0 = __builtin_amdgcn_mfma_f32_32x32x16_bf16(b0, qr[d0], p0, 0, 0, 0); p1 = __builtin_amdgcn_mfma_f32_32x32x16_bf16(b1, qr[d0], p1, 0, 0, 0); }
+            f32x16 p0, p1;
+            KLOAD(bsl);
+            p0 = __builtin_amdgcn_mfma_f32_32x32x16_bf16(kf[0], qr[0], negm, 0, 0, 0); p1 = __builtin_amdgcn_mfma_f32_32x32x16_bf16(kf[1], qr[0], negm, 0, 0, 0);
+#pragma unroll
+            for (int d0 = 1; d0 < 4; ++d0) { p0 = __builtin_amdgcn_mfma_f32_32x32x16_bf16(kf[2 * d0], qr[d0], p0, 0, 0, 0); p1 = __builtin_amdgcn_mfma_f32_32x32x16_bf16(kf[2 * d0 + 1], qr[d0], p1, 0, 0, 0); }
             float alpha; bf16x8 pa0, pa1, pa2, pa3;
-            softmax_tile(p0, p1, m_reg, l_reg, alpha, pa0, pa1, pa2, pa3);
-            ATT_RESC(alpha);
-            pv_all(o, vb0 + b * SHM_V, pa0, pa1, pa2, pa3);
-            asm volatile("s_waitcnt vmcnt(0)" ::: "memory");
-            __syncthreads();
-        }
+            softmax_rel(p0, p1, m_reg, negm, alpha, j == 0, pa0, pa1, pa2, pa3);
+            ATT_RESC2(alpha);
+            if (j + DF_D <= NT) asm volatile("s_waitcnt vmcnt(%0) lgkmcnt(0)" :: "n"(3 * (DF_D - 2)) : "memory"); else asm volatile("s_waitcnt vmcnt(0) lgkmcnt(0)" ::: "memory");
+            BAR();
+            if (j + DF_D < NT) { const int b2 = bsl >= 1 ? bsl - 1 : DF_R - 1; DDMA(j + DF_D, b2); }
+            const int bn = bsl == DF_R - 1 ? 0 : bsl + 1;
+            pv_all_pre(o, lsum, vb0 + bsl * SHM_V, pa0, pa1, pa2, pa3);
+            bsl = bn;
+        }
+#undef KLOAD
+        asm volatile("s_waitcnt lgkmcnt(0)" ::: "memory");
+        BAR();
 #undef DDMA
-        if (hi == 0) li_l[r32] = l_reg;
-        asm volatile("s_waitcnt lgkmcnt(0)" ::: "memory");
         float rli[16];
 #pragma unroll
-        for (int r = 0; r < 16; ++r) rli[r] = __builtin_amdgcn_rcpf(li_l[crow(r, hi)]);
-        f32x4* o1v = (f32x4*)o1s + tid * 16;
+        for (int r = 0; r < 16; ++r) rli[r] = __builtin_amdgcn_rcpf(lsum[r]);
+        f32x4* o1v = (f32x4*)((char*)o1s + (unsigned)tid * 256u);
         if (s == 0) {
 #pragma unroll
             for (int d = 0; d < 4; ++d)
@@ -450,7 +528,7 @@
             float gs[4];
 #pragma unroll
             for (int d = 0; d < 4; ++d) gs[d] = g_sub[d * 32 + r32] * (1.0f - LAM_INIT);
-            bf16_t* stg = (bf16_t*)(lds + OFF_STG) + wid * 4096;
+            bf16_t* stg = (bf16_t*)(lds + DF_STG) + wid * 4096;
 #pragma unroll
             for (int r = 0; r < 16; ++r) {
                 float q = (o[0][r] * o[0][r] + o[1][r] * o[1][r]) + (o[2][r] * o[2][r] + o[3][r] * o[3][r]);
@@ -460,16 +538,18 @@
                 for (int d = 0; d < 4; ++d) stg[crow(r, hi) * 128 + d * 32 + r32] = (bf16_t)f2bf(o[d][r] * rn * gs[d]);
             }
             asm volatile("s_waitcnt lgkmcnt(0)" ::: "memory");
-            bf16_t* gp = mix + (size_t)(rowbase + q0 + wid * 32 + (lane >> 4)) * DM + 1024 + h * 128 + (lane & 15) * 8;
-#pragma unroll
-            for (int i = 0; i < 8; ++i) { const u32x4 v = *(const u32x4*)(stg + (i * 4 + (lane >> 4)) * 128 + (lane & 15) * 8); *(u32x4*)gp = v; gp += 4 * DM; }
-        }
-    }
+            const unsigned goff = ((unsigned)(rowbase + q0 + wid * 32 + (lane >> 4)) * DM + 1024 + h * 128 + (lane & 15) * 8) * 2u;
+#pragma unroll
+            for (int i = 0; i < 8; ++i) { const u32x4 v = *(const u32x4*)(stg + (i * 4 + (lane >> 4)) * 128 + (lane & 15) * 8); *(u32x4*)((char*)mix + goff + (unsigned)(i * 4 * DM * 2)) = v; }
+            asm volatile("s_waitcnt lgkmcnt(0)" ::: "memory"); BAR();
+        }
+    }
+#undef BAR
 }
 
 __device__ __forceinline__ void na_unit(const bf16_t* __restrict__ proj, bf16_t* __restrict__ mix, const float* __restrict__ rpb,
-                                        int rowbase, int ROWS, int h, int rg, char* lds) {
-    const int tid = tid_l(), wid = tid >> 6, lane = tid & 63, r32 = lane & 31, hi = lane >> 5;
+                                        int rowbase, int ROWS, int h, int rg, char* lds, int widk) {
+    const int tid = tid_l(widk), wid = tid >> 6, lane = tid & 63, r32 = lane & 31, hi = lane >> 5;
     char* V_lds = lds; char* K_lds = lds + OFF_K;
     float* wsf = (float*)(lds + OFF_WS) + wid * 64; float* li_l = wsf; float* al_l = wsf + 32;
     float* rpbL = (float*)(lds + OFF_RPB);
@@ -583,6 +663,7 @@
 __global__ void __launch_bounds__(NTHREADS, 2) fwd_kernel(Args a) {
     extern __shared__ __attribute__((aligned(16))) unsigned char lds[];
     LAS unsigned char* ldsl = (LAS unsigned char*)lds;
+    const int widk = __builtin_amdgcn_readfirstlane((int)(threadIdx.x >> 6));
     const int G = gridDim.x, bx = blockIdx.x, vcu = (G % 8 == 0) ? (bx % 8) * (G / 8) + bx / 8 : bx;
 #define x_p (ap->in[0])
 #define x_s (ap->in[1])
@@ -633,14 +714,15 @@
 #define MIX XB
 #define H2B XB
     const int lo = a.ph_lo, hi_ph = a.ph_hi;
+    if (lo < 0) cg::this_grid().sync();
 #ifdef ONLY_PHASE
 #define IN(k) ((k) == ONLY_PHASE && lo <= (k) && (k) < hi_ph)
 #else
 #define IN(k) (lo <= (k) && (k) < hi_ph)
 #endif
-#define SEAM(k) do { if (IN(k) && IN((k) + 1)) cg::this_grid().sync(); } while (0)
+#define SEAM(k) do { if (IN(k) && IN((k) + 1)) { WSP(); grid_barrier((unsigned*)(ws + WS_BAR), (unsigned)((k) + 1 - lo) * (unsigned)G, tid_l(widk)); } } while (0)
     const int NGW = G * 8;
-#define TIDS() const int tid = tid_l(), lane = tid & 63, wave = __builtin_amdgcn_readfirstlane(tid >> 6), gw = vcu * 8 + wave; (void)lane; (void)gw
+#define TIDS() const int tid = tid_l(widk), lane = tid & 63, wave = __builtin_amdgcn_readfirstlane(tid >> 6), gw = vcu * 8 + wave; (void)lane; (void)gw
 
     if (IN(0)) { WSP(); TIDS();
         LAS float* scr = (LAS float*)(ldsl + wave * 16384);
@@ -679,31 +761,35 @@
         pg8::Sched S{(const char*)XB, (const char*)WIN, (const char*)MN, (const char*)WMKV, MT / 256, INW / 256, (MT / 256) * (INW / 256), NMEM / 256, (NMEM / 256) * 16,
                      (size_t)256 * DM * 2, (size_t)256 * DM * 2, 0, G, bx};
         pg8::EpiInProj E{PROJ, KB, VB, RS0, ROPE};
-        pg8::gemm_phase<pg8::EpiInProj, pg8::Sched, true, true>(ldsl, DM, DM, S, E);
+        pg8::gemm_phase<pg8::EpiInProj, pg8::Sched, true, true>(ldsl, widk, DM, DM, S, E);
     }
     SEAM(1);
 
     if (IN(2)) { WSP(); TIDS();
 #if !defined(P2_PART) || P2_PART == 1
         { pg8::PreSched S{(const char*)KB, (const char*)VB, (const char*)WMQ, (const char*)WMO, G, bx}; pg8::EpiPre E{WQK, WVO};
-          pg8::gemm_phase<pg8::EpiPre, pg8::PreSched, true, true>(ldsl, 512, DM, S, E); }
+          pg8::gemm_phase<pg8::EpiPre, pg8::PreSched, true, true>(ldsl, widk, 512, DM, S, E); }
 #endif
         __syncthreads();
 #if !defined(P2_PART) || P2_PART == 2
         for (int id = vcu; id < 1024 + 512; id += G) {
             const bool pr = id < 1024; const int i2 = pr ? id : id - 1024;
             const int rg = pr ? (i2 & 63) : (i2 & 15), h = pr ? ((i2 >> 6) & 7) : ((i2 >> 4) & 7), b = pr ? (i2 >> 9) : (i2 >> 7);
-            att::na_unit(PROJ, MIX, rpb, pr ? b * TP : NP + b * TS, pr ? TP / 64 : TS / 64, h, rg, (char*)lds);
+            att::na_unit(PROJ, MIX, rpb, pr ? b * TP : NP + b * TS, pr ? TP / 64 : TS / 64, h, rg, (char*)lds, widk);
         }
 #endif
 #if !defined(P2_PART) || P2_PART == 3
         float lam;
-        { const float a1 = wave_sum(lam_q1[lane] * lam_k1[lane]), a2 = wave_sum(lam_q2[lane] * lam_k2[lane]); lam = __expf(a1) - __expf(a2) + LAM_INIT; }
+        { const float a1 = wave_sum(lam_q1[lane] * lam_k1[lane]), a2 = wave_sum(lam_q2[lane] * lam_k2[lane]); lam = __expf(a1) - __expf(a2) + LAM_INIT; lam = __builtin_bit_cast(float, __builtin_amdgcn_readfirstlane(__builtin_bit_cast(int, lam))); }
         float* o1s = O1S + (size_t)bx * 64 * NTHREADS;
+#ifndef DIFF_REPS
+#define DIFF_REPS 1
+#endif
+        for (int rep = 0; rep < DIFF_REPS; ++rep)
         for (int id = vcu; id < 1024 + 512; id += G) {
             const bool pr = id < 1024; const int i2 = pr ? id : id - 1024;
             const int qb = pr ? (i2 & 63) : (i2 & 15), bh = pr ? (i2 >> 6) : (i2 >> 4);
-            att::diff_unit(PROJ, MIX, o1s, g_subln, lam, pr ? (bh >> 3) * TP : NP + (bh >> 3) * TS, pr ? TP : TS, bh & 7, qb, (char*)lds);
+            att::diff_unit(PROJ, MIX, o1s, g_subln, lam, pr ? (bh >> 3) * TP : NP + (bh >> 3) * TS, pr ? TP : TS, bh & 7, qb, (char*)lds, widk);
         }
 #endif
     }
@@ -711,15 +797,15 @@
 
     if (IN(3)) { WSP();
         pg8::Sched S{(const char*)MIX, (const char*)WOUT, nullptr, nullptr, MT / 256, DM / 256, (MT / 256) * (DM / 256), 1, 0, (size_t)256 * DM * 2, (size_t)256 * DM * 2, 0, G, bx};
-        pg8::EpiX E{x_p, x_s, out, H1B, SS};
-        pg8::gemm_phase<pg8::EpiX, pg8::Sched, true, true>(ldsl, DM, DM, S, E);
+        pg8::EpiX E{x_p, x_s, H1B, SS};
+        pg8::gemm_phase<pg8::EpiX, pg8::Sched, true, true>(ldsl, widk, DM, DM, S, E);
     }
     SEAM(3);
 
     if (IN(4)) { WSP();
         pg8::Sched S{(const char*)H1B, (const char*)WQK, nullptr, nullptr, MT / 256, NSW / 256, (MT / 256) * (NSW / 256), 1, 0, (size_t)256 * DM * 2, (size_t)256 * DM * 2, (size_t)NSW * DM * 2, G, bx};
         pg8::EpiS E{SB, SS};
-        pg8::gemm_phase<pg8::EpiS, pg8::Sched, true, true>(ldsl, DM, DM, S, E);
+        pg8::gemm_phase<pg8::EpiS, pg8::Sched, true, true>(ldsl, widk, DM, DM, S, E);
     }
     SEAM(4);
 
@@ -737,30 +823,38 @@
 
     if (IN(6)) { WSP();
         pg8::Sched S{(const char*)PB, (const char*)WVO, nullptr, nullptr, MT / 256, DM / 256, (MT / 256) * (DM / 256), 1, 0, (size_t)256 * NSW * 2, (size_t)256 * NSW * 2, (size_t)DM * NSW * 2, G, bx};
-        pg8::EpiResid E{out, out, H2B, SS};
-        pg8::gemm_phase<pg8::EpiResid, pg8::Sched, true, true>(ldsl, NSW, NSW, S, E);
+        pg8::EpiResid E{nullptr, H1B, H2B, DM, SS};
+        pg8::gemm_phase<pg8::EpiResid, pg8::Sched, true, true>(ldsl, widk, NSW, NSW, S, E);
     }
     SEAM(6);
 
     if (IN(7)) { WSP();
         pg8::Sched S{(const char*)H2B, (const char*)WGU, nullptr, nullptr, MT / 256, NGU / 256, (MT / 256) * (NGU / 256), 1, 0, (size_t)256 * DM * 2, (size_t)256 * DM * 2, 0, G, bx};
         pg8::EpiGU E{ACT, SS};
-        pg8::gemm_phase<pg8::EpiGU, pg8::Sched, true, true>(ldsl, DM, DM, S, E);
+        pg8::gemm_phase<pg8::EpiGU, pg8::Sched, true, true>(ldsl, widk, DM, DM, S, E);
     }
     SEAM(7);
 
     if (IN(8)) { WSP();
         pg8::Sched S{(const char*)ACT, (const char*)WDN, nullptr, nullptr, MT / 256, DM / 256, (MT / 256) * (DM / 256), 1, 0, (size_t)256 * DFF * 2, (size_t)256 * DFF * 2, 0, G, bx};
-        pg8::EpiResid E{out, out, nullptr, SS};
-        pg8::gemm_phase<pg8::EpiResid, pg8::Sched, true, true>(ldsl, DFF, DFF, S, E);
+        pg8::EpiResid E{nullptr, H2B, (bf16_t*)out + DM, 2 * DM, SS};
+        pg8::gemm_phase<pg8::EpiResid, pg8::Sched, true, true>(ldsl, widk, DFF, DFF, S, E);
     }
     SEAM(8);
 
     if (IN(9)) { WSP(); TIDS();
         for (int m = gw; m < MT; m += NGW) {
-            const float rr = pg8::row_rs(SS, m); f32x4* op = (f32x4*)(out + (size_t)m * DM) + lane; const f32x4* gp = (const f32x4*)g_final + lane;
-#pragma unroll
-            for (int j = 0; j < 8; ++j) { const f32x4 v = op[64 * j], g = gp[64 * j]; op[64 * j] = v * rr * g; }
+            float sq = lane < 32 ? SS[(size_t)m * 32 + lane] : 0.f; sq = wave_sum(sq); const float rr = __builtin_amdgcn_rsqf(sq * (1.0f / DM) + RMS_EPS);
+            const u32x2* hp = (const u32x2*)((const bf16_t*)out + (size_t)m * (2 * DM) + DM) + lane;
+            u32x2 hv[8];
+#pragma unroll
+            for (int j = 0; j < 8; ++j) hv[j] = hp[64 * j];
+            asm volatile("s_waitcnt vmcnt(0)" ::: "memory");
+            f32x4* op = (f32x4*)(out + (size_t)m * DM) + lane; const f32x4* gp = (const f32x4*)g_final + lane;
+#pragma unroll
+            for (int j = 0; j < 8; ++j) { const f32x4 g = gp[64 * j];
+                const f32x4 v = (f32x4){__uint_as_float(hv[j].x << 16), __uint_as_float(hv[j].x & 0xffff0000u), __uint_as_float(hv[j].y << 16), __uint_as_float(hv[j].y & 0xffff0000u)};
+                op[64 * j] = v * rr * g; }
         }
     }
 #undef IN
@@ -836,6 +930,7 @@
     for (int p = 0; p < NPHASE; ++p) { a.ph_lo = p; a.ph_hi = p + 1; hipLaunchKernelGGL(fwd_kernel, dim3(grid), dim3(NTHREADS), LDS_BYTES, stream, a); }
 #else
     a.ph_lo = 0; a.ph_hi = NPHASE;
+    (void)hipMemsetAsync((char*)d_ws + WS_BAR, 0, 256, stream);
     void* args[] = {&a};
     hipError_t e = hipLaunchCooperativeKernel((const void*)fwd_kernel, dim3(grid), dim3(NTHREADS), args, LDS_BYTES, stream);
     if (e != hipSuccess) fprintf(stderr, "cooperative launch failed: %s (grid %d)\n", hipGetErrorString(e), grid);
```

New measurement: 10.51 ms. 1.04x faster.
